# Kernel optimization log

Measured on AMD Instinct MI355X. Metric: run time of the kernel, lower is better.

## Reference

```python
"""Hybrid bidirectional encoder trunk: DEPTH layers, each a macaron sandwich-normalised block

    x = x + 1/2 * PostNorm(SwiGLU_1(PreNorm(x)))
    x = x + PostNorm(W_out [ Fourier-heads(u_A) ; MultiScalePool-groups(u_B) ]),  u = PreNorm(x) W_in
    x = x + 1/2 * PostNorm(SwiGLU_2(PreNorm(x)))

The token-mixing sub-layer uses parallel head groups (Hymba style): ONE combined input
projection W_in whose output columns are split between 4 Fourier heads (FNet-style real part of
the 2-D DFT over (positions, head channels), then a per-head linear map) and 4 pooling groups
(PoolFormer-style centred mean pooling with windows 2/4/8/16 in cumulative-sum form, minus the
token, then a per-group linear map and a learned per-channel scale). Head-group outputs are
concatenated and passed through ONE output projection W_out.

Inputs : x (BATCH, SEQ, D_MODEL) float32, per-layer parameters stacked on a leading DEPTH axis.
Output : (BATCH, SEQ, D_MODEL) float32.
"""
import jax, jax.numpy as jnp
from jax import lax

D_MODEL = 1024
BATCH = 16
SEQ = 2048
DEPTH = 4

D_MIX = D_MODEL
D_FOURIER = D_MIX // 2
D_POOL = D_MIX - D_FOURIER
N_FOURIER_HEADS = 4
FOURIER_HEAD_DIM = D_FOURIER // N_FOURIER_HEADS
POOL_WINDOWS = (2, 4, 8, 16)
N_POOL_GROUPS = len(POOL_WINDOWS)
POOL_GROUP_DIM = D_POOL // N_POOL_GROUPS
D_FF = 128 * ((8 * D_MODEL // 3 + 127) // 128)
EPS = 1e-6


def rms_norm(x, g):
    xf = x.astype(jnp.float32)
    y = xf * lax.rsqrt(jnp.mean(xf * xf, axis=-1, keepdims=True) + EPS)
    return (y * g.astype(jnp.float32)).astype(x.dtype)


def swiglu(h, w_gate, w_up, w_down):
    a = jnp.einsum('bsd,df->bsf', h, w_gate)
    b = jnp.einsum('bsd,df->bsf', h, w_up)
    return jnp.einsum('bsf,fd->bsd', jax.nn.silu(a) * b, w_down)


def fourier_heads(u, w):
    B, S, _ = u.shape
    uh = u.reshape(B, S, N_FOURIER_HEADS, FOURIER_HEAD_DIM).astype(jnp.float32)
    f = jnp.fft.fft2(uh, axes=(1, 3), norm='ortho').real.astype(u.dtype)
    return jnp.einsum('bshc,hcd->bshd', f, w).reshape(B, S, D_FOURIER)


def centred_window_mean(u, radius):
    S = u.shape[1]
    cs = jnp.pad(jnp.cumsum(u, axis=1), ((0, 0), (1, 0), (0, 0)))
    cs = jnp.pad(cs, ((0, 0), (radius, radius), (0, 0)), mode='edge')
    win = cs[:, 2 * radius + 1:2 * radius + 1 + S] - cs[:, :S]
    t = jnp.arange(S)
    count = (jnp.minimum(t + radius, S - 1) - jnp.maximum(t - radius, 0) + 1).astype(jnp.float32)
    return win / count[None, :, None]


def pool_groups(u, w, scale):
    B, S, _ = u.shape
    uf = u.reshape(B, S, N_POOL_GROUPS, POOL_GROUP_DIM).astype(jnp.float32)
    diffs = jnp.stack(
        [centred_window_mean(uf[:, :, g], win // 2) - uf[:, :, g] for g, win in enumerate(POOL_WINDOWS)],
        axis=2).astype(u.dtype)
    y = jnp.einsum('bsgc,gcd->bsgd', diffs, w).reshape(B, S, D_POOL)
    return y * scale


def setup_inputs(seed: int = 0) -> dict:
    key = jax.random.key(seed)
    ks = jax.random.split(key, 24)

    def normal(k, shape, fan_in):
        return jax.random.normal(k, shape, jnp.float32) * (fan_in ** -0.5)

    def gain(k, shape):
        return 1.0 + 0.02 * jax.random.normal(k, shape, jnp.float32)

    L, D, F = DEPTH, D_MODEL, D_FF
    return {
        "x": jax.random.normal(ks[0], (BATCH, SEQ, D), jnp.float32),
        "ffn1_pre_g": gain(ks[1], (L, D)),
        "ffn1_w_gate": normal(ks[2], (L, D, F), D),
        "ffn1_w_up": normal(ks[3], (L, D, F), D),
        "ffn1_w_down": normal(ks[4], (L, F, D), F),
        "ffn1_post_g": gain(ks[5], (L, D)),
        "mix_pre_g": gain(ks[6], (L, D)),
        "w_in": normal(ks[7], (L, D, D_MIX), D),
        "fourier_w": normal(ks[8], (L, N_FOURIER_HEADS, FOURIER_HEAD_DIM, FOURIER_HEAD_DIM), FOURIER_HEAD_DIM),
        "pool_w": normal(ks[9], (L, N_POOL_GROUPS, POOL_GROUP_DIM, POOL_GROUP_DIM), POOL_GROUP_DIM),
        "pool_scale": gain(ks[10], (L, D_POOL)),
        "w_out": normal(ks[11], (L, D_MIX, D), D_MIX),
        "mix_post_g": gain(ks[12], (L, D)),
        "ffn2_pre_g": gain(ks[13], (L, D)),
        "ffn2_w_gate": normal(ks[14], (L, D, F), D),
        "ffn2_w_up": normal(ks[15], (L, D, F), D),
        "ffn2_w_down": normal(ks[16], (L, F, D), F),
        "ffn2_post_g": gain(ks[17], (L, D)),
    }


def reference(x, ffn1_pre_g, ffn1_w_gate, ffn1_w_up, ffn1_w_down, ffn1_post_g,
              mix_pre_g, w_in, fourier_w, pool_w, pool_scale, w_out, mix_post_g,
              ffn2_pre_g, ffn2_w_gate, ffn2_w_up, ffn2_w_down, ffn2_post_g):
    for l in range(DEPTH):
        h = rms_norm(x, ffn1_pre_g[l])
        x = x + 0.5 * rms_norm(swiglu(h, ffn1_w_gate[l], ffn1_w_up[l], ffn1_w_down[l]), ffn1_post_g[l])

        h = rms_norm(x, mix_pre_g[l])
        u = jnp.einsum('bsd,dm->bsm', h, w_in[l])
        y_fourier = fourier_heads(u[..., :D_FOURIER], fourier_w[l])
        y_pool = pool_groups(u[..., D_FOURIER:], pool_w[l], pool_scale[l])
        y = jnp.einsum('bsm,md->bsd', jnp.concatenate([y_fourier, y_pool], axis=-1), w_out[l])
        x = x + rms_norm(y, mix_post_g[l])

        h = rms_norm(x, ffn2_pre_g[l])
        x = x + 0.5 * rms_norm(swiglu(h, ffn2_w_gate[l], ffn2_w_up[l], ffn2_w_down[l]), ffn2_post_g[l])
    return x
```

## Files before the change

kernel.hip:

```cpp
#include <hip/hip_runtime.h>
#include <hip/hip_cooperative_groups.h>
#include <cstdio>
#include <cstdint>
namespace cg = cooperative_groups;

#ifndef GEMM_REPS
#define GEMM_REPS 1
#endif
#ifndef NORM_REPS
#define NORM_REPS 1
#endif
#ifndef POOL_REPS
#define POOL_REPS 1
#endif
#ifndef FOLD_REPS
#define FOLD_REPS 1
#endif
#ifndef PREP_REPS
#define PREP_REPS 1
#endif
#ifndef MULTI_LAUNCH
#define MULTI_LAUNCH 0
#endif

#define LAS __attribute__((address_space(3)))
typedef unsigned short bf16_t;
typedef short bf16x8 __attribute__((ext_vector_type(8)));
typedef float f32x4 __attribute__((ext_vector_type(4)));
typedef unsigned u32x4 __attribute__((ext_vector_type(4)));
typedef unsigned u32x2 __attribute__((ext_vector_type(2)));

__device__ __forceinline__ int tid_opaque() { int t; asm volatile("v_mov_b32 %0, %1" : "=v"(t) : "v"(threadIdx.x)); return t; }

constexpr int NTOK = 32768, DM = 1024, FF = 2816, NL = 4, SEQ = 2048, NB = 16;
constexpr float EPS = 1e-6f;
constexpr int NTHREADS = 512;
constexpr int LDS_STAGE = 131072;
constexpr int LDS_BYTES = LDS_STAGE + 16;

constexpr size_t SZ_WGU = (size_t)NL * 2 * 5632 * 1024 * 2;
constexpr size_t SZ_WD = (size_t)NL * 2 * 1024 * 2816 * 2;
constexpr size_t SZ_WA = (size_t)NL * 1024 * 1024 * 2;
constexpr size_t SZ_WB = (size_t)NL * 512 * 1024 * 2;
constexpr size_t SZ_WO = (size_t)NL * 1024 * 1024 * 2;
constexpr size_t SZ_TM = (size_t)2048 * 2048 * 2;
constexpr size_t SZ_MCS = (size_t)NL * 4 * 128 * 256 * 4;
constexpr size_t SZ_H = (size_t)NTOK * 1024 * 2;
constexpr size_t SZ_Y = (size_t)NTOK * 1024 * 2;
constexpr size_t SZ_HID = (size_t)NTOK * 2816 * 2;
constexpr size_t OFF_WGU = 0;
constexpr size_t OFF_WD = OFF_WGU + SZ_WGU;
constexpr size_t OFF_WA = OFF_WD + SZ_WD;
constexpr size_t OFF_WB = OFF_WA + SZ_WA;
constexpr size_t OFF_WO = OFF_WB + SZ_WB;
constexpr size_t OFF_TM = OFF_WO + SZ_WO;
constexpr size_t OFF_MCS = OFF_TM + SZ_TM;
constexpr size_t OFF_H = OFF_MCS + SZ_MCS;
constexpr size_t OFF_Y = OFF_H + SZ_H;
constexpr size_t OFF_HID = OFF_Y + SZ_Y;
constexpr size_t OFF_PT = OFF_HID;
constexpr size_t SZ_PT = (size_t)NB * 512 * 2048 * 2;
constexpr size_t OFF_Q = OFF_PT + SZ_PT;
constexpr size_t SZ_Q = (size_t)NTOK * 512 * 2;
constexpr size_t OFF_YCAT = OFF_Q + SZ_Q;
constexpr size_t SZ_YCAT = (size_t)NTOK * 1024 * 2;
constexpr size_t OFF_HF = OFF_YCAT;
constexpr size_t SZ_HF = (size_t)2 * NB * 1024 * 1024 * 2;
constexpr size_t OFF_BAR = OFF_HID + SZ_HID;
constexpr size_t SZ_BAR = 16384;
constexpr size_t OFF_NYQ = OFF_BAR + SZ_BAR;
constexpr size_t SZ_NYQ = (size_t)NB * 512 * 4;
constexpr size_t WS_END = OFF_NYQ + SZ_NYQ;
static_assert(OFF_YCAT + SZ_YCAT <= OFF_BAR && OFF_HF + SZ_HF <= OFF_BAR, "alias region");

struct Params { const float* in[18]; float* out; unsigned char* ws; int ph_lo, ph_hi; };

namespace pg8 {
constexpr int BM = 256, BK = 64, HALF = 128, HTB = HALF * BK * 2, STAGE_BYTES = 8 * HTB, NXCD = 8, WGM = 8;
__host__ __device__ __forceinline__ int lds_byte(int r, int c) { const int st = (r >> 4) * 2 + (c >> 5), rr = r & 15, cc = c & 31, ob = rr * 64 + cc * 2; return st * 1024 + (ob ^ (((ob >> 9) & 1) << 5)); }
__host__ __device__ __forceinline__ void stage_rc(int b, int& R, int& C) { const int st = b / 1024, sb = b % 1024, swz = sb ^ (((sb >> 9) & 1) << 5); R = (st >> 1) * 16 + swz / 64; C = (st & 1) * 32 + (swz % 64) / 2; }
__host__ __device__ __forceinline__ int perm32(int rho) { const int n = rho >> 4, i = rho & 15; return 8 * (i >> 2) + 4 * n + (i & 3); }

struct Unit { int pm, pn; };
struct Gemm { const bf16_t* A; const bf16_t* Bt; int M, N, K; };

struct Order {
    int nM, nN, nwg, G, c, mode;
    __device__ void init(int M, int N, int G_, int c_, int mode_) { nM = M / BM; nN = N / BM; nwg = (mode_ == 2) ? 256 : nM * nN; G = G_; c = c_; mode = mode_; }
    __device__ bool next(int i, Unit& u) const {
        const long L = (long)i * G + c; if (L >= nwg) return false;
        if (mode == 1) { const int xcd = (int)L & 7, j = (int)L >> 3; const int b = 2 * xcd + (j >> 4); u.pn = b * 2 + ((j >> 3) & 1); u.pm = j & 7; return true; }
        if (mode == 2) { const int uu = ((int)L & 7) * 32 + ((int)L >> 3), part = uu >> 7, j = uu & 127; u.pm = part * 2 + (j & 1); u.pn = part * 64 + (j >> 1); return true; }
        int wgid = (int)L; { const int q = nwg / NXCD, r = nwg % NXCD, xcd = wgid % NXCD, off = wgid / NXCD; wgid = (xcd < r ? xcd * (q + 1) : r * (q + 1) + (xcd - r) * q) + off; }
        const int nig = WGM * nN, gid = wgid / nig, fm = gid * WGM, gsz = (nM - fm) < WGM ? (nM - fm) : WGM;
        u.pm = fm + ((wgid % nig) % gsz); u.pn = (wgid % nig) / gsz; return true;
    }
    __device__ __forceinline__ void a_ready(const Unit&) const {}
    __device__ __forceinline__ void done(const Unit&) const {}
};

__device__ __forceinline__ unsigned cvt_pk_bf16(float lo, float hi) { unsigned r; asm volatile("v_cvt_pk_bf16_f32 %0, %1, %2" : "=v"(r) : "v"(lo), "v"(hi)); return r; }

struct EpiMap {
    static constexpr bool PERM = true, AFTER_DRAIN = false;
    bf16_t* O; int ldc; int mode; int dry; const float* nyq;
    __device__ __forceinline__ void operator()(const f32x4 (&acc)[2][2][4][2], const Unit& u, int wr, int wc, int fr, int fq) const {
        if (dry) return;
        size_t tb; int ld = ldc;
        if (mode == 0) tb = (size_t)u.pm * 256 * (size_t)ldc + (size_t)u.pn * 256;
        else if (mode == 1) { const int pnl = u.pn & 63; tb = ((size_t)((pnl >> 2) * 512 + (u.pm & 1) * 256)) * 2048 + (size_t)((u.pm >> 1) * 1024 + (pnl & 3) * 256); ld = 2048; }
        else { tb = ((size_t)((u.pn >> 1) * 2048 + u.pm * 256)) * 1024 + (size_t)((u.pn & 1) * 256); ld = 1024; }
        bf16_t* base = O + tb + (size_t)(wr * 64 + fr) * ld + wc * 32 + 8 * fq;
#pragma unroll
        for (int ai = 0; ai < 2; ++ai)
#pragma unroll
            for (int m = 0; m < 4; ++m) { bf16_t* rowp = base + (size_t)(ai * HALF + m * 16) * ld;
#pragma unroll
                for (int bj = 0; bj < 2; ++bj) { f32x4 v0 = acc[ai][bj][m][0], v1 = acc[ai][bj][m][1];
                    if (mode == 2) { const float* q = nyq + (u.pn >> 1) * 512 + (u.pn & 1) * 256 + bj * HALF + wc * 32 + 8 * fq; const float sg = (fr & 1) ? (-1.0f / 512.0f) : (1.0f / 512.0f);
                        v0 += *(const f32x4*)q * sg; v1 += *(const f32x4*)(q + 4) * sg; }
                    u32x4 w; w.x = cvt_pk_bf16(v0[0], v0[1]); w.y = cvt_pk_bf16(v0[2], v0[3]); w.z = cvt_pk_bf16(v1[0], v1[1]); w.w = cvt_pk_bf16(v1[2], v1[3]);
                    *(u32x4*)(rowp + bj * HALF) = w; } }
    }
};
__device__ __forceinline__ float silu_mul(float a, float b) { return a * __builtin_amdgcn_rcpf(1.0f + __expf(-a)) * b; }
struct EpiSwiGLU {
    static constexpr bool PERM = true, AFTER_DRAIN = false;
    bf16_t* O; int dry;
    __device__ __forceinline__ void operator()(const f32x4 (&acc)[2][2][4][2], const Unit& u, int wr, int wc, int fr, int fq) const {
        if (dry) return;
        bf16_t* base = O + (size_t)(u.pm * 256 + wr * 64 + fr) * FF + u.pn * 128 + wc * 32 + 8 * fq;
#pragma unroll
        for (int ai = 0; ai < 2; ++ai)
#pragma unroll
            for (int m = 0; m < 4; ++m) { bf16_t* rowp = base + (size_t)(ai * HALF + m * 16) * FF;
                const f32x4 g0 = acc[ai][0][m][0], g1 = acc[ai][0][m][1], u0 = acc[ai][1][m][0], u1 = acc[ai][1][m][1];
                u32x4 w; w.x = cvt_pk_bf16(silu_mul(g0[0], u0[0]), silu_mul(g0[1], u0[1])); w.y = cvt_pk_bf16(silu_mul(g0[2], u0[2]), silu_mul(g0[3], u0[3]));
                w.z = cvt_pk_bf16(silu_mul(g1[0], u1[0]), silu_mul(g1[1], u1[1])); w.w = cvt_pk_bf16(silu_mul(g1[2], u1[2]), silu_mul(g1[3], u1[3]));
                *(u32x4*)rowp = w; }
    }
};

template <class Epi, class Sched, bool ALIGN_EPI = false, bool SP2 = false>
__device__ __forceinline__ void gemm_phase(LAS unsigned char* lds, const Gemm g, const Sched& S, const Epi& E) {
    const int tid = tid_opaque(), wid = __builtin_amdgcn_readfirstlane(tid >> 6), lane = tid & 63, wr = wid >> 2, wc = wid & 3, fr = lane & 15, fq = lane >> 4;
    const int K = g.K, nt = K / BK;
    unsigned voffA[2], voffB[2];
#pragma unroll
    for (int i = 0; i < 2; ++i) { int R, C; stage_rc(tid * 16 + i * 8192, R, C); const int Rb = Epi::PERM ? ((R & ~31) + perm32(R & 31)) : R;
        voffA[i] = (unsigned)(R * K + C) * 2u; voffB[i] = (unsigned)(Rb * K + C) * 2u; }
    const size_t kstep = (size_t)(BK * 2);
    const size_t hstep = (size_t)HALF * K * 2;
    const size_t tstep = 2 * hstep;
    const unsigned ldsw = (unsigned)wid * 1024u;
    const int aoff = lds_byte(wr * 64 + fr, fq * 8), boff = lds_byte(wc * 32 + fr, fq * 8);
#define PG8_SA(b, h) (((b) * 2 + (h)) * HTB)
#define PG8_SB(b, h) ((4 + (b) * 2 + (h)) * HTB)
#define PG8_STAGE(bufoff, gbase, voff) do { _Pragma("unroll") for (int _i = 0; _i < 2; ++_i) \
        __builtin_amdgcn_global_load_lds((const unsigned*)((const char*)(gbase) + (voff)[_i]), (LAS unsigned*)(lds + (bufoff) + ldsw + _i * 8192), 16, 0, 0); } while (0)
#define PG8_LDA(dst, b, h) do { _Pragma("unroll") for (int m = 0; m < 4; ++m) _Pragma("unroll") for (int k = 0; k < 2; ++k) dst[m][k] = *(const LAS bf16x8*)(lds + PG8_SA(b, h) + aoff + m * 2048 + k * 1024); } while (0)
#define PG8_LDB(dst, b, h) do { _Pragma("unroll") for (int n = 0; n < 2; ++n) _Pragma("unroll") for (int k = 0; k < 2; ++k) dst[n][k] = *(const LAS bf16x8*)(lds + PG8_SB(b, h) + boff + n * 2048 + k * 1024); } while (0)
#define PG8_MMA(ai, bj, At, Bt) do { __builtin_amdgcn_s_setprio(1); _Pragma("unroll") for (int m = 0; m < 4; ++m) _Pragma("unroll") for (int n = 0; n < 2; ++n) _Pragma("unroll") for (int k = 0; k < 2; ++k) \
        acc[ai][bj][m][n] = __builtin_amdgcn_mfma_f32_16x16x32_bf16(Bt[n][k], At[m][k], acc[ai][bj][m][n], 0, 0, 0); __builtin_amdgcn_s_setprio(0); } while (0)
#define PG8_WAIT_V(n) asm volatile("s_waitcnt vmcnt(" #n ")" ::: "memory")
#define PG8_WAIT_L(n) asm volatile("s_waitcnt lgkmcnt(" #n ")" ::: "memory")
#define PG8_BAR __builtin_amdgcn_s_barrier()
#define PG8_SCHED __builtin_amdgcn_sched_barrier(0)
    Unit cur, nxt; int ui = 0;
    if (!S.next(0, cur)) return;
    f32x4 acc[2][2][4][2];
#pragma unroll
    for (int a = 0; a < 2; ++a)
#pragma unroll
        for (int b = 0; b < 2; ++b)
#pragma unroll
            for (int m = 0; m < 4; ++m)
#pragma unroll
                for (int n = 0; n < 2; ++n) acc[a][b][m][n] = (f32x4){0.f, 0.f, 0.f, 0.f};
    bf16x8 At[4][2], B0[2][2], B1[2][2];
    const char* cA = (const char*)g.A + (size_t)cur.pm * tstep; const char* cB = (const char*)g.Bt + (size_t)cur.pn * tstep;
    S.a_ready(cur);
    if constexpr (SP2) {
        PG8_STAGE(PG8_SB(0, 0), cB, voffB); PG8_STAGE(PG8_SB(0, 1), cB + hstep, voffB); PG8_STAGE(PG8_SA(0, 0), cA, voffA); PG8_STAGE(PG8_SA(0, 1), cA + hstep, voffA);
        if (wr == 1) PG8_BAR;
        PG8_WAIT_V(2); PG8_BAR;
        PG8_STAGE(PG8_SB(1, 0), cB + kstep, voffB); PG8_STAGE(PG8_SA(1, 0), cA + kstep, voffA); PG8_STAGE(PG8_SB(1, 1), cB + hstep + kstep, voffB);
        PG8_WAIT_V(6); PG8_BAR;
    } else {
        PG8_STAGE(PG8_SB(0, 0), cB, voffB); PG8_STAGE(PG8_SA(0, 0), cA, voffA); PG8_STAGE(PG8_SB(0, 1), cB + hstep, voffB); PG8_STAGE(PG8_SA(0, 1), cA + hstep, voffA);
        if (wr == 1) PG8_BAR;
        PG8_WAIT_V(4); PG8_BAR;
        PG8_STAGE(PG8_SB(1, 0), cB + kstep, voffB); PG8_STAGE(PG8_SA(1, 0), cA + kstep, voffA); PG8_STAGE(PG8_SB(1, 1), cB + hstep + kstep, voffB);
        PG8_WAIT_V(6); PG8_BAR;
    }
    for (;;) {
        const bool has_next = S.next(ui + 1, nxt);
        const char* nA = has_next ? (const char*)g.A + (size_t)nxt.pm * tstep : cA; const char* nB = has_next ? (const char*)g.Bt + (size_t)nxt.pn * tstep : cB;
        for (int t = 0; t < nt; t += 2) {
            const bool last = (t == nt - 2);
            const char* a1 = cA + (size_t)(t + 1) * kstep;
            const char* a2 = last ? nA : cA + (size_t)(t + 2) * kstep; const char* b2 = last ? nB : cB + (size_t)(t + 2) * kstep;
            const char* a3 = a2 + kstep; const char* b3 = b2 + kstep;
            if (last && has_next) S.a_ready(nxt);
            if constexpr (SP2) {
            PG8_LDB(B0, 0, 0); PG8_LDB(B1, 0, 1); PG8_SCHED; PG8_LDA(At, 0, 0); PG8_STAGE(PG8_SA(1, 1), a1 + hstep, voffA);
            PG8_WAIT_V(8); PG8_WAIT_L(0); PG8_BAR; PG8_MMA(0, 0, At, B0); PG8_MMA(0, 1, At, B1); PG8_BAR; PG8_SCHED;
            PG8_LDA(At, 0, 1); PG8_STAGE(PG8_SB(0, 0), b2, voffB); PG8_STAGE(PG8_SB(0, 1), b2 + hstep, voffB); PG8_STAGE(PG8_SA(0, 0), a2, voffA);
            PG8_WAIT_V(8); PG8_WAIT_L(0); PG8_BAR; PG8_MMA(1, 0, At, B0); PG8_MMA(1, 1, At, B1); PG8_BAR; PG8_SCHED;
            PG8_LDB(B0, 1, 0); PG8_LDB(B1, 1, 1); PG8_SCHED; PG8_LDA(At, 1, 0); PG8_STAGE(PG8_SA(0, 1), a2 + hstep, voffA);
            PG8_WAIT_V(8); PG8_WAIT_L(0); PG8_BAR; PG8_MMA(0, 0, At, B0); PG8_MMA(0, 1, At, B1); PG8_BAR; PG8_SCHED;
            PG8_LDA(At, 1, 1); PG8_STAGE(PG8_SB(1, 0), b3, voffB); PG8_STAGE(PG8_SB(1, 1), b3 + hstep, voffB); PG8_STAGE(PG8_SA(1, 0), a3, voffA);
            PG8_WAIT_V(8); PG8_WAIT_L(0); PG8_BAR; PG8_MMA(1, 0, At, B0); PG8_MMA(1, 1, At, B1); PG8_BAR; PG8_SCHED;
            } else {
            PG8_LDB(B0, 0, 0); PG8_SCHED; PG8_LDA(At, 0, 0); PG8_STAGE(PG8_SA(1, 1), a1 + hstep, voffA);
            PG8_WAIT_L(8); PG8_BAR; PG8_WAIT_L(0); PG8_MMA(0, 0, At, B0); PG8_BAR; PG8_SCHED;
            PG8_LDB(B1, 0, 1); PG8_STAGE(PG8_SB(0, 0), b2, voffB);
            PG8_BAR; PG8_WAIT_L(0); PG8_MMA(0, 1, At, B1); PG8_BAR;
            PG8_LDA(At, 0, 1); PG8_STAGE(PG8_SA(0, 0), a2, voffA);
            PG8_BAR; PG8_WAIT_L(0); PG8_MMA(1, 0, At, B0); PG8_BAR; PG8_SCHED;
            PG8_STAGE(PG8_SB(0, 1), b2 + hstep, voffB);
            PG8_WAIT_V(6); PG8_BAR; PG8_MMA(1, 1, At, B1); PG8_BAR;
            PG8_LDB(B0, 1, 0); PG8_SCHED; PG8_LDA(At, 1, 0); PG8_STAGE(PG8_SA(0, 1), a2 + hstep, voffA);
            PG8_WAIT_L(8); PG8_BAR; PG8_WAIT_L(0); PG8_MMA(0, 0, At, B0); PG8_BAR; PG8_SCHED;
            PG8_LDB(B1, 1, 1); PG8_STAGE(PG8_SB(1, 0), b3, voffB);
            PG8_BAR; PG8_WAIT_L(0); PG8_MMA(0, 1, At, B1); PG8_BAR;
            PG8_LDA(At, 1, 1); PG8_STAGE(PG8_SA(1, 0), a3, voffA);
            PG8_BAR; PG8_WAIT_L(0); PG8_MMA(1, 0, At, B0); PG8_BAR; PG8_SCHED;
            PG8_STAGE(PG8_SB(1, 1), b3 + hstep, voffB);
            PG8_WAIT_V(6); PG8_BAR; PG8_MMA(1, 1, At, B1); PG8_BAR;
            }
        }
        if constexpr (ALIGN_EPI) { if (wr == 0) PG8_BAR; }
        if constexpr (!Epi::AFTER_DRAIN) { E(acc, cur, wr, wc, fr, fq); S.done(cur); }
        if (!has_next) break;
#pragma unroll
        for (int a = 0; a < 2; ++a)
#pragma unroll
            for (int b = 0; b < 2; ++b)
#pragma unroll
                for (int m = 0; m < 4; ++m)
#pragma unroll
                    for (int n = 0; n < 2; ++n) acc[a][b][m][n] = (f32x4){0.f, 0.f, 0.f, 0.f};
        cur = nxt; cA = nA; cB = nB; ++ui;
        if constexpr (ALIGN_EPI) { if (wr == 1) PG8_BAR; }
    }
    PG8_WAIT_V(0);
    if constexpr (!ALIGN_EPI) { if (wr == 0) PG8_BAR; }
    PG8_BAR;
#undef PG8_SA
#undef PG8_SB
#undef PG8_STAGE
#undef PG8_LDA
#undef PG8_LDB
#undef PG8_MMA
#undef PG8_WAIT_V
#undef PG8_WAIT_L
#undef PG8_BAR
#undef PG8_SCHED
}
}

__device__ __forceinline__ float wave_sum(float v) {
    v += __shfl_xor(v, 32); v += __shfl_xor(v, 16); v += __shfl_xor(v, 8); v += __shfl_xor(v, 4); v += __shfl_xor(v, 2); v += __shfl_xor(v, 1); return v;
}
__device__ __forceinline__ float bf_lo(unsigned u) { return __uint_as_float(u << 16); }
__device__ __forceinline__ float bf_hi(unsigned u) { return __uint_as_float(u & 0xffff0000u); }

struct NormRows { f32x4 x0[4], x1[4]; u32x2 y0[4], y1[4]; };
__device__ __forceinline__ void norm_rows_of(int q, bool fold, int& r0, int& r1) {
    if (fold) { const int b = q >> 10, k = q & 1023; r0 = b * SEQ + k; r1 = b * SEQ + (k == 0 ? SEQ / 2 : SEQ - k); }
    else { r0 = q; r1 = q + NTOK / 2; }
}
__device__ __forceinline__ void norm_load(NormRows& r, const bf16_t* y, const float* xin, int r0, int r1, int lane, bool has_y) {
    const size_t o0 = (size_t)r0 * DM + lane * 4, o1 = (size_t)r1 * DM + lane * 4;
#pragma unroll
    for (int j = 0; j < 4; ++j) { r.x0[j] = __builtin_nontemporal_load((const f32x4*)(xin + o0 + 256 * j)); r.x1[j] = __builtin_nontemporal_load((const f32x4*)(xin + o1 + 256 * j)); }
    if (has_y) {
#pragma unroll
        for (int j = 0; j < 4; ++j) { r.y0[j] = __builtin_nontemporal_load((const u32x2*)(y + o0 + 256 * j)); r.y1[j] = __builtin_nontemporal_load((const u32x2*)(y + o1 + 256 * j)); }
    }
}
__device__ __forceinline__ void norm_phase(const bf16_t* y, const float* xin, float* xout, bf16_t* h, bf16_t* hf, const float* gpost, const float* gpre, float coef, int G) {
    const int tid = tid_opaque(); const int lane = tid & 63, wid = tid >> 6;
    const int gw = blockIdx.x * 8 + wid, nw = G * 8;
    const bool has_y = (y != nullptr), has_h = (h != nullptr), fold = (hf != nullptr);
    f32x4 gp[4], gq[4];
#pragma unroll
    for (int j = 0; j < 4; ++j) {
        gp[j] = has_y ? *(const f32x4*)(gpost + lane * 4 + 256 * j) : (f32x4){0.f, 0.f, 0.f, 0.f};
        gq[j] = has_h ? *(const f32x4*)(gpre + lane * 4 + 256 * j) : (f32x4){0.f, 0.f, 0.f, 0.f};
    }
    NormRows cur, nxt;
    int r0, r1;
    if (gw < NTOK / 2) { norm_rows_of(gw, fold, r0, r1); norm_load(cur, y, xin, r0, r1, lane, has_y); }
    for (int q = gw; q < NTOK / 2; q += nw) {
        norm_rows_of(q, fold, r0, r1);
        if (q + nw < NTOK / 2) { int n0, n1; norm_rows_of(q + nw, fold, n0, n1); norm_load(nxt, y, xin, n0, n1, lane, has_y); }
        const size_t o0 = (size_t)r0 * DM + lane * 4, o1 = (size_t)r1 * DM + lane * 4;
        f32x4 x0[4], x1[4];
#pragma unroll
        for (int j = 0; j < 4; ++j) { x0[j] = cur.x0[j]; x1[j] = cur.x1[j]; }
        if (has_y) {
            f32x4 v0[4], v1[4]; float s0 = 0.f, s1 = 0.f;
#pragma unroll
            for (int j = 0; j < 4; ++j) {
                v0[j] = (f32x4){bf_lo(cur.y0[j].x), bf_hi(cur.y0[j].x), bf_lo(cur.y0[j].y), bf_hi(cur.y0[j].y)};
                v1[j] = (f32x4){bf_lo(cur.y1[j].x), bf_hi(cur.y1[j].x), bf_lo(cur.y1[j].y), bf_hi(cur.y1[j].y)};
                s0 += (v0[j][0] * v0[j][0] + v0[j][1] * v0[j][1]) + (v0[j][2] * v0[j][2] + v0[j][3] * v0[j][3]);
                s1 += (v1[j][0] * v1[j][0] + v1[j][1] * v1[j][1]) + (v1[j][2] * v1[j][2] + v1[j][3] * v1[j][3]);
            }
            s0 = wave_sum(s0); s1 = wave_sum(s1);
            const float c0 = coef * rsqrtf(s0 * (1.0f / DM) + EPS), c1 = coef * rsqrtf(s1 * (1.0f / DM) + EPS);
#pragma unroll
            for (int j = 0; j < 4; ++j) { x0[j] += v0[j] * gp[j] * c0; x1[j] += v1[j] * gp[j] * c1; }
        }
#pragma unroll
        for (int j = 0; j < 4; ++j) { *(f32x4*)(xout + o0 + 256 * j) = x0[j]; *(f32x4*)(xout + o1 + 256 * j) = x1[j]; }
        if (has_h) {
            float s0 = 0.f, s1 = 0.f;
#pragma unroll
            for (int j = 0; j < 4; ++j) {
                s0 += (x0[j][0] * x0[j][0] + x0[j][1] * x0[j][1]) + (x0[j][2] * x0[j][2] + x0[j][3] * x0[j][3]);
                s1 += (x1[j][0] * x1[j][0] + x1[j][1] * x1[j][1]) + (x1[j][2] * x1[j][2] + x1[j][3] * x1[j][3]);
            }
            s0 = wave_sum(s0); s1 = wave_sum(s1);
            const float c0 = rsqrtf(s0 * (1.0f / DM) + EPS), c1 = rsqrtf(s1 * (1.0f / DM) + EPS);
            const int kf = q & 1023; const float fs = (kf == 0) ? 0.f : 1.f;
            const size_t oe = ((size_t)(q >> 10) * 1024 + kf) * DM + lane * 4, oo = oe + (size_t)NB * 1024 * DM;
#pragma unroll
            for (int j = 0; j < 4; ++j) {
                const f32x4 a = x0[j] * gq[j] * c0, b = x1[j] * gq[j] * c1;
                u32x2 wa, wb; wa.x = pg8::cvt_pk_bf16(a[0], a[1]); wa.y = pg8::cvt_pk_bf16(a[2], a[3]); wb.x = pg8::cvt_pk_bf16(b[0], b[1]); wb.y = pg8::cvt_pk_bf16(b[2], b[3]);
                *(u32x2*)(h + o0 + 256 * j) = wa; *(u32x2*)(h + o1 + 256 * j) = wb;
                if (fold) { const f32x4 e = a + b * fs, o = (a - b) * fs;
                    u32x2 we, wo; we.x = pg8::cvt_pk_bf16(e[0], e[1]); we.y = pg8::cvt_pk_bf16(e[2], e[3]); wo.x = pg8::cvt_pk_bf16(o[0], o[1]); wo.y = pg8::cvt_pk_bf16(o[2], o[3]);
                    *(u32x2*)(hf + oe + 256 * j) = we; *(u32x2*)(hf + oo + 256 * j) = wo; }
            }
        }
        cur = nxt;
    }
}

__device__ __forceinline__ void transpose_phase(const Params& p, LAS unsigned char* lds, int G) {
    LAS float* T = (LAS float*)lds;
    const int tid = tid_opaque();
    constexpr int TPL = 4480;
    const int nrounds = NL * TPL / 4;
    bf16_t* WGU = (bf16_t*)(p.ws + OFF_WGU); bf16_t* WD = (bf16_t*)(p.ws + OFF_WD); bf16_t* WO = (bf16_t*)(p.ws + OFF_WO);
    for (int R = blockIdx.x; R < nrounds; R += G) {
        const int ti0 = R * 4, l = ti0 / TPL, r = ti0 % TPL; int m = r / 704; if (m > 6) m = 6; const int t0 = r - m * 704;
        const float* src; int N, tn; bf16_t* dst; int ldd, kind;
        if (m == 0) { src = p.in[2] + (size_t)l * 1024 * 2816; N = 2816; tn = 44; dst = WGU + (size_t)(l * 2 + 0) * 5632 * 1024; ldd = 1024; kind = 0; }
        else if (m == 1) { src = p.in[3] + (size_t)l * 1024 * 2816; N = 2816; tn = 44; dst = WGU + (size_t)(l * 2 + 0) * 5632 * 1024; ldd = 1024; kind = 1; }
        else if (m == 2) { src = p.in[4] + (size_t)l * 2816 * 1024; N = 1024; tn = 16; dst = WD + (size_t)(l * 2 + 0) * 1024 * 2816; ldd = 2816; kind = 2; }
        else if (m == 3) { src = p.in[14] + (size_t)l * 1024 * 2816; N = 2816; tn = 44; dst = WGU + (size_t)(l * 2 + 1) * 5632 * 1024; ldd = 1024; kind = 0; }
        else if (m == 4) { src = p.in[15] + (size_t)l * 1024 * 2816; N = 2816; tn = 44; dst = WGU + (size_t)(l * 2 + 1) * 5632 * 1024; ldd = 1024; kind = 1; }
        else if (m == 5) { src = p.in[16] + (size_t)l * 2816 * 1024; N = 1024; tn = 16; dst = WD + (size_t)(l * 2 + 1) * 1024 * 2816; ldd = 2816; kind = 2; }
        else { src = p.in[11] + (size_t)l * 1024 * 1024; N = 1024; tn = 16; dst = WO + (size_t)l * 1024 * 1024; ldd = 1024; kind = 2; }
        f32x4 v[4][2];
#pragma unroll
        for (int q = 0; q < 4; ++q) { const int t = t0 + q, kt = t / tn, ntile = t - kt * tn;
#pragma unroll
            for (int i = 0; i < 2; ++i) v[q][i] = *(const f32x4*)(src + (size_t)(kt * 64 + (tid >> 4) + 32 * i) * N + ntile * 64 + (tid & 15) * 4); }
#pragma unroll
        for (int q = 0; q < 4; ++q)
#pragma unroll
            for (int i = 0; i < 2; ++i) { LAS float* d = T + q * 4160 + ((tid >> 4) + 32 * i) * 65 + (tid & 15) * 4; d[0] = v[q][i][0]; d[1] = v[q][i][1]; d[2] = v[q][i][2]; d[3] = v[q][i][3]; }
        __syncthreads();
#pragma unroll
        for (int q = 0; q < 4; ++q) { const int t = t0 + q, kt = t / tn, ntile = t - kt * tn;
            const int nl = tid >> 3, k8 = (tid & 7) * 8; const int n = ntile * 64 + nl;
            const int drow = (kind == 2) ? n : ((n >> 7) * 256 + (n & 127) + (kind == 1 ? 128 : 0));
            const LAS float* s = T + q * 4160 + k8 * 65 + nl;
            u32x4 w; w.x = pg8::cvt_pk_bf16(s[0], s[65]); w.y = pg8::cvt_pk_bf16(s[130], s[195]); w.z = pg8::cvt_pk_bf16(s[260], s[325]); w.w = pg8::cvt_pk_bf16(s[390], s[455]);
            *(u32x4*)(dst + (size_t)drow * ldd + kt * 64 + k8) = w; }
        __syncthreads();
    }
}

__device__ __forceinline__ void tm_phase(const Params& p, int G) {
    bf16_t* TM = (bf16_t*)(p.ws + OFF_TM);
    const int total = 2048 * 2048 / 8; const int tid = tid_opaque();
    for (int e = blockIdx.x * NTHREADS + tid; e < total; e += G * NTHREADS) {
        const int s = e >> 8, k0 = (e & 255) * 8; float v[8];
#pragma unroll
        for (int j = 0; j < 8; ++j) { const int k = k0 + j, kk = k & 1023; const int ph = (s * kk) & 2047; const float a = (float)ph * (1.0f / 1024.0f);
            v[j] = (k < 1024) ? cospif(a) * (1.0f / 512.0f) : -sinpif(a) * (1.0f / 512.0f); }
        u32x4 w; w.x = pg8::cvt_pk_bf16(v[0], v[1]); w.y = pg8::cvt_pk_bf16(v[2], v[3]); w.z = pg8::cvt_pk_bf16(v[4], v[5]); w.w = pg8::cvt_pk_bf16(v[6], v[7]);
        *(u32x4*)(TM + (size_t)e * 8) = w;
    }
}

__device__ __forceinline__ void nyq_phase(const bf16_t* WA, const bf16_t* H, float* nyq, int G) {
    const int tid = tid_opaque(), lane = tid & 63, wid = tid >> 6;
    for (int t = blockIdx.x * 8 + wid; t < NB * 512; t += G * 8) {
        const int b = t >> 9, n = t & 511;
        const bf16_t* w = WA + (size_t)n * 1024 + lane * 8; const bf16_t* h = H + ((size_t)b * SEQ + 1024) * 1024 + lane * 8;
        float acc = 0.f;
#pragma unroll
        for (int j = 0; j < 2; ++j) { const u32x4 a = *(const u32x4*)(w + 512 * j), c = *(const u32x4*)(h + 512 * j);
            acc += bf_lo(a.x) * bf_lo(c.x) + bf_hi(a.x) * bf_hi(c.x) + bf_lo(a.y) * bf_lo(c.y) + bf_hi(a.y) * bf_hi(c.y) + bf_lo(a.z) * bf_lo(c.z) + bf_hi(a.z) * bf_hi(c.z) + bf_lo(a.w) * bf_lo(c.w) + bf_hi(a.w) * bf_hi(c.w); }
        acc = wave_sum(acc);
        if (lane == 0) nyq[t] = acc;
    }
}

__device__ __forceinline__ void mcs_phase(const Params& p, LAS unsigned char* lds, int G) {
    LAS float* tab = (LAS float*)lds;
    const int tid = tid_opaque();
    if (tid < 128) { const float a = (float)tid * (1.0f / 64.0f); tab[tid] = cospif(a); tab[128 + tid] = sinpif(a); }
    __syncthreads();
    float* MCS = (float*)(p.ws + OFF_MCS); const float* fw = p.in[8];
    const int total = NL * 4 * 128 * 256;
    for (int e = blockIdx.x * NTHREADS + tid; e < total; e += G * NTHREADS) {
        const int col = e & 255, c = (e >> 8) & 127, lh = e >> 15; const int part = col >> 7, d = col & 127;
        const float* w = fw + (size_t)lh * 128 * 128 + d; float acc = 0.f;
        for (int k = 0; k < 128; ++k) acc += tab[part * 128 + ((c * k) & 127)] * w[(size_t)k * 128];
        MCS[e] = acc;
    }
    __syncthreads();
}

__device__ __forceinline__ void fold_phase(const Params& p, LAS unsigned char* lds, int G) {
    LAS float* Wt = (LAS float*)lds;
    LAS float* Mt = (LAS float*)(lds + 64 * 132 * 4);
    const int tid = tid_opaque();
    const float* MCS = (const float*)(p.ws + OFF_MCS);
    bf16_t* WA = (bf16_t*)(p.ws + OFF_WA); bf16_t* WB = (bf16_t*)(p.ws + OFF_WB);
    const int nitems = NL * 24 * 16;
    for (int it = blockIdx.x; it < nitems; it += G) {
        const int kb = it & 15, ch = (it >> 4) % 24, l = (it >> 4) / 24;
        const float* win = p.in[7] + (size_t)l * 1024 * 1024;
        const float* msrc; int ldm, wcol; bf16_t* dst; const float* scl = nullptr;
        if (ch < 16) { const int h = ch >> 2, cc = ch & 3; msrc = MCS + (size_t)(l * 4 + h) * 128 * 256 + cc * 64; ldm = 256; wcol = h * 128;
            dst = WA + ((size_t)l * 1024 + (cc >> 1) * 512 + h * 128 + (cc & 1) * 64) * 1024; }
        else { const int g = (ch - 16) >> 1, d0 = ((ch - 16) & 1) * 64; msrc = p.in[9] + (size_t)(l * 4 + g) * 128 * 128 + d0; ldm = 128; wcol = 512 + g * 128;
            dst = WB + ((size_t)l * 512 + g * 128 + d0) * 1024; scl = p.in[10] + (size_t)l * 512 + g * 128 + d0; }
#pragma unroll
        for (int i = 0; i < 4; ++i) { const int kk = (tid >> 5) + 16 * i, c4 = (tid & 31) * 4;
            *(LAS f32x4*)(Wt + kk * 132 + c4) = *(const f32x4*)(win + (size_t)(kb * 64 + kk) * 1024 + wcol + c4); }
#pragma unroll
        for (int i = 0; i < 4; ++i) { const int c = (tid >> 4) + 32 * i, j4 = (tid & 15) * 4;
            f32x4 mv = *(const f32x4*)(msrc + (size_t)c * ldm + j4);
            if (scl) mv *= *(const f32x4*)(scl + j4);
            *(LAS f32x4*)(Mt + c * 64 + j4) = mv; }
        __syncthreads();
        const int j = tid & 63, k8 = (tid >> 6) * 8;
        float acc[8];
#pragma unroll
        for (int q = 0; q < 8; ++q) acc[q] = 0.f;
        for (int c4 = 0; c4 < 32; ++c4) {
            const float m0 = Mt[(c4 * 4 + 0) * 64 + j], m1 = Mt[(c4 * 4 + 1) * 64 + j], m2 = Mt[(c4 * 4 + 2) * 64 + j], m3 = Mt[(c4 * 4 + 3) * 64 + j];
#pragma unroll
            for (int q = 0; q < 8; ++q) { const f32x4 w = *(const LAS f32x4*)(Wt + (k8 + q) * 132 + c4 * 4); acc[q] += (w[0] * m0 + w[1] * m1) + (w[2] * m2 + w[3] * m3); }
        }
        u32x4 w; w.x = pg8::cvt_pk_bf16(acc[0], acc[1]); w.y = pg8::cvt_pk_bf16(acc[2], acc[3]); w.z = pg8::cvt_pk_bf16(acc[4], acc[5]); w.w = pg8::cvt_pk_bf16(acc[6], acc[7]);
        *(u32x4*)(dst + (size_t)j * 1024 + kb * 64 + k8) = w;
        __syncthreads();
    }
}

template <int R> __device__ __forceinline__ void pool_group(const LAS unsigned char* tile, int tl, int s, int g, int c16, bf16_t* orow) {
    float a[8];
#pragma unroll
    for (int q = 0; q < 8; ++q) a[q] = 0.f;
    const LAS unsigned char* base = tile + (tl + 8 - R) * 1024 + g * 256 + c16 * 16;
    u32x4 c;
#pragma unroll
    for (int j = 0; j <= 2 * R; ++j) { const u32x4 v = *(const LAS u32x4*)(base + j * 1024); if (j == R) c = v;
        a[0] += bf_lo(v.x); a[1] += bf_hi(v.x); a[2] += bf_lo(v.y); a[3] += bf_hi(v.y); a[4] += bf_lo(v.z); a[5] += bf_hi(v.z); a[6] += bf_lo(v.w); a[7] += bf_hi(v.w); }
    const int lo = (s - R < 0) ? 0 : s - R, hi = (s + R > SEQ - 1) ? SEQ - 1 : s + R;
    const float inv = 1.0f / (float)(hi - lo + 1);
    u32x4 w; w.x = pg8::cvt_pk_bf16(a[0] * inv - bf_lo(c.x), a[1] * inv - bf_hi(c.x)); w.y = pg8::cvt_pk_bf16(a[2] * inv - bf_lo(c.y), a[3] * inv - bf_hi(c.y));
    w.z = pg8::cvt_pk_bf16(a[4] * inv - bf_lo(c.z), a[5] * inv - bf_hi(c.z)); w.w = pg8::cvt_pk_bf16(a[6] * inv - bf_lo(c.w), a[7] * inv - bf_hi(c.w));
    *(u32x4*)(orow + g * 128 + c16 * 8) = w;
}
__device__ __forceinline__ void pool_load(u32x4 (&v)[6], const bf16_t* Q, int ti, int tid) {
    const int b = ti >> 6, s0 = (ti & 63) * 32;
#pragma unroll
    for (int k = 0; k < 6; ++k) { const int id = tid + 512 * k, row = id >> 6, c = id & 63, s = s0 - 8 + row;
        v[k] = (s >= 0 && s < SEQ) ? *(const u32x4*)(Q + ((size_t)(b * SEQ + s)) * 512 + c * 8) : (u32x4){0u, 0u, 0u, 0u}; }
}
__device__ __forceinline__ void pool_phase(const Params& p, LAS unsigned char* lds, int G) {
    const bf16_t* Q = (const bf16_t*)(p.ws + OFF_Q); bf16_t* YC = (bf16_t*)(p.ws + OFF_YCAT);
    const int tid = tid_opaque(), lane = tid & 63, wid = tid >> 6;
    const int ntiles = NTOK / 32;
    u32x4 v[6];
    if ((int)blockIdx.x < ntiles) pool_load(v, Q, blockIdx.x, tid);
    for (int ti = blockIdx.x; ti < ntiles; ti += G) {
#pragma unroll
        for (int k = 0; k < 6; ++k) *(LAS u32x4*)(lds + (size_t)(tid + 512 * k) * 16) = v[k];
        __syncthreads();
        if (ti + G < ntiles) pool_load(v, Q, ti + G, tid);
        const int b = ti >> 6, s0 = (ti & 63) * 32, tl = wid * 4 + (lane >> 4), c16 = lane & 15, s = s0 + tl;
        bf16_t* orow = YC + ((size_t)(b * SEQ + s)) * 1024 + 512;
        pool_group<1>(lds, tl, s, 0, c16, orow); pool_group<2>(lds, tl, s, 1, c16, orow); pool_group<4>(lds, tl, s, 2, c16, orow); pool_group<8>(lds, tl, s, 3, c16, orow);
        __syncthreads();
    }
}

#define XB_TMO      128
#define XB_XCNT(j)  (256  + 64 * (j))
#define XB_XSUB(j)  (1280 + 64 * (j))
#define XB_XGEN(j)  (2304 + 64 * (j))
#define XB_TOP      3328
#define XB_TOPGEN   3392
#define XCD_BAR_WORDS 3456
#define XB_SPIN_CAP (1u << 22)
__device__ __forceinline__ unsigned xb_ld(unsigned* p)              { return __hip_atomic_load(p, __ATOMIC_RELAXED, __HIP_MEMORY_SCOPE_AGENT); }
__device__ __forceinline__ unsigned xb_add(unsigned* p, unsigned v) { return __hip_atomic_fetch_add(p, v, __ATOMIC_RELAXED, __HIP_MEMORY_SCOPE_AGENT); }
__device__ __forceinline__ unsigned xb_xcc_id() { return (unsigned)__builtin_amdgcn_s_getreg((3 << 11) | 20) & 0xFu; }
#define XB_SPIN(cond, bar) do { unsigned _sp = 0; while (cond) { __builtin_amdgcn_s_sleep(1); \
    if ((++_sp & 255u) == 0u) { if (xb_ld(&(bar)[XB_TMO])) break; if (_sp > XB_SPIN_CAP) { atomicAdd(&(bar)[XB_TMO], 1u); break; } } } } while (0)
struct XcdBarrier { unsigned* bar; unsigned x; volatile LAS unsigned* st; };
__device__ __forceinline__ XcdBarrier xcd_barrier_post(unsigned* bar, volatile LAS unsigned* st) {
    XcdBarrier b; b.bar = bar; b.x = xb_xcc_id(); b.st = st;
    if (threadIdx.x == 0) (void)xb_add(&bar[XB_XCNT(b.x)], 1u);
    return b;
}
__device__ __forceinline__ void xcd_barrier_complete(unsigned* bar, unsigned x, unsigned& nloc, unsigned& nx) {
    const unsigned G = gridDim.x * gridDim.y * gridDim.z;
    unsigned sum, cnt, mine, sp = 0u;
    for (;;) {
        sum = 0u; cnt = 0u; mine = 0u;
#pragma unroll
        for (unsigned j = 0; j < 16; ++j) { const unsigned c = xb_ld(&bar[XB_XCNT(j)]); sum += c; cnt += (c > 0u) ? 1u : 0u; mine = (j == x) ? c : mine; }
        if (sum == G) break;
        __builtin_amdgcn_s_sleep(1);
        if ((++sp & 255u) == 0u) { if (xb_ld(&bar[XB_TMO])) break; if (sp > XB_SPIN_CAP) { atomicAdd(&bar[XB_TMO], 1u); break; } }
    }
    nloc = mine > 0u ? mine : 1u; nx = cnt > 0u ? cnt : 1u;
}
__device__ __forceinline__ void xcd_barrier(const XcdBarrier& b) {
    asm volatile("s_waitcnt vmcnt(0)" ::: "memory");
    __syncthreads();
    if (threadIdx.x == 0) {
        unsigned* bar = b.bar;
        __builtin_amdgcn_s_waitcnt(0);
        unsigned nloc = b.st[0], nx = b.st[1];
        if (nloc == 0u) { xcd_barrier_complete(bar, b.x, nloc, nx); b.st[0] = nloc; b.st[1] = nx; }
        const unsigned old = xb_add(&bar[XB_XSUB(b.x)], 1u);
        const unsigned gen = old / nloc;
        if (old + 1u == (gen + 1u) * nloc) {
            __builtin_amdgcn_fence(__ATOMIC_RELEASE, "agent");
            asm volatile("s_waitcnt vmcnt(0)" ::: "memory");
            const unsigned og = xb_add(&bar[XB_TOP], 1u);
            const unsigned tg = og / nx;
            if (og + 1u == (tg + 1u) * nx) xb_add(&bar[XB_TOPGEN], 1u);
            else XB_SPIN(xb_ld(&bar[XB_TOPGEN]) == tg, bar);
            __builtin_amdgcn_fence(__ATOMIC_ACQUIRE, "agent");
            xb_add(&bar[XB_XGEN(b.x)], 1u);
            asm volatile("s_waitcnt vmcnt(0)" ::: "memory");
        } else {
            XB_SPIN(xb_ld(&bar[XB_XGEN(b.x)]) == gen, bar);
            __builtin_amdgcn_fence(__ATOMIC_ACQUIRE, "agent");
            asm volatile("s_waitcnt vmcnt(0)" ::: "memory");
        }
    }
    __syncthreads();
}

constexpr int NPHASES = 2 + NL * 10;
__global__ void __launch_bounds__(NTHREADS, 2) fwd_kernel(Params p) {
    extern __shared__ __attribute__((aligned(16))) unsigned char lds_raw[];
    LAS unsigned char* lds = (LAS unsigned char*)lds_raw;
    cg::grid_group grid = cg::this_grid();
    const int G = gridDim.x;
    volatile LAS unsigned* bst = (volatile LAS unsigned*)(lds + LDS_STAGE);
    if (threadIdx.x == 0) { bst[0] = 0u; bst[1] = 0u; }
    __syncthreads();
    XcdBarrier xbar = xcd_barrier_post((unsigned*)(p.ws + OFF_BAR), bst);
    bf16_t* WGU = (bf16_t*)(p.ws + OFF_WGU); bf16_t* WD = (bf16_t*)(p.ws + OFF_WD); bf16_t* WA = (bf16_t*)(p.ws + OFF_WA); bf16_t* WB = (bf16_t*)(p.ws + OFF_WB);
    bf16_t* WO = (bf16_t*)(p.ws + OFF_WO); bf16_t* TM = (bf16_t*)(p.ws + OFF_TM); bf16_t* H = (bf16_t*)(p.ws + OFF_H); bf16_t* Y = (bf16_t*)(p.ws + OFF_Y);
    bf16_t* HID = (bf16_t*)(p.ws + OFF_HID); bf16_t* PT = (bf16_t*)(p.ws + OFF_PT); bf16_t* Q = (bf16_t*)(p.ws + OFF_Q); bf16_t* YC = (bf16_t*)(p.ws + OFF_YCAT);
    bf16_t* HF = (bf16_t*)(p.ws + OFF_HF); float* NYQ = (float*)(p.ws + OFF_NYQ);

    for (int ph = p.ph_lo; ph < p.ph_hi; ++ph) {
        if (ph > p.ph_lo) { if (ph == p.ph_lo + 1) grid.sync(); else xcd_barrier(xbar); }
        if (ph == 0) {
            for (int rep = 0; rep < PREP_REPS; ++rep) {
            transpose_phase(p, lds, G);
            tm_phase(p, G);
            mcs_phase(p, lds, G);
            }
            norm_phase(nullptr, p.in[0], p.out, H, nullptr, nullptr, p.in[1], 0.f, G);
            continue;
        }
        if (ph == 1) { for (int rep = 0; rep < FOLD_REPS; ++rep) fold_phase(p, lds, G); continue; }
        const int l = (ph - 2) / 10, s = (ph - 2) % 10;
        if (s == 0 || s == 7) {
            const int f = (s == 7);
            pg8::Gemm g{H, WGU + (size_t)(l * 2 + f) * 5632 * 1024, NTOK, 5632, 1024};
            pg8::Order S; S.init(NTOK, 5632, G, (int)blockIdx.x, 0);
            pg8::EpiSwiGLU E{HID, 0};
            for (int rep = 0; rep < GEMM_REPS; ++rep) { E.dry = (rep > 0 && p.ph_lo >= 0); pg8::gemm_phase<pg8::EpiSwiGLU, pg8::Order, true, true>(lds, g, S, E); }
        } else if (s == 2 || s == 6 || s == 9) {
            const float* gpost = (s == 2 ? p.in[5] : s == 6 ? p.in[12] : p.in[17]) + (size_t)l * DM;
            const float* gpre = (s == 2 ? p.in[6] + (size_t)l * DM : s == 6 ? p.in[13] + (size_t)l * DM : p.in[1] + (size_t)(l + 1) * DM);
            const bool fin = (s == 9 && l == NL - 1);
            norm_phase(Y, p.out, p.out, fin ? nullptr : H, s == 2 ? HF : nullptr, gpost, gpre, s == 6 ? 1.0f : 0.5f, G);
        } else {
            const int nsub = (s == 3) ? 2 : 1;
            if (s == 3) nyq_phase(WA + (size_t)l * 1024 * 1024, H, NYQ, G);
            for (int sub = 0; sub < nsub; ++sub) {
                pg8::Gemm g; pg8::Order S; pg8::EpiMap E;
                if (s == 1 || s == 8) { const int f = (s == 8); g = pg8::Gemm{HID, WD + (size_t)(l * 2 + f) * 1024 * 2816, NTOK, 1024, 2816}; S.init(NTOK, 1024, G, (int)blockIdx.x, 0); E = pg8::EpiMap{Y, 1024, 0, 0, nullptr}; }
                else if (s == 3 && sub == 0) { g = pg8::Gemm{WA + (size_t)l * 1024 * 1024, HF, 1024, NTOK, 1024}; S.init(1024, NTOK, G, (int)blockIdx.x, 2); E = pg8::EpiMap{PT, 2048, 1, 0, nullptr}; }
                else if (s == 3) { g = pg8::Gemm{H, WB + (size_t)l * 512 * 1024, NTOK, 512, 1024}; S.init(NTOK, 512, G, (int)blockIdx.x, 0); E = pg8::EpiMap{Q, 512, 0, 0, nullptr}; }
                else if (s == 4) { g = pg8::Gemm{TM, PT, 2048, 8192, 2048}; S.init(2048, 8192, G, (int)blockIdx.x, 1); E = pg8::EpiMap{YC, 1024, 2, 0, NYQ}; }
                else { g = pg8::Gemm{YC, WO + (size_t)l * 1024 * 1024, NTOK, 1024, 1024}; S.init(NTOK, 1024, G, (int)blockIdx.x, 0); E = pg8::EpiMap{Y, 1024, 0, 0, nullptr}; }
                for (int rep = 0; rep < GEMM_REPS; ++rep) { E.dry = (rep > 0 && p.ph_lo >= 0); pg8::gemm_phase<pg8::EpiMap, pg8::Order, true, true>(lds, g, S, E); }
            }
            if (s == 4) for (int rep = 0; rep < POOL_REPS; ++rep) pool_phase(p, lds, G);
        }
    }
}

extern "C" void kernel_launch(void* const* d_in, const int* in_sizes, int n_in, void* d_out, int out_size, void* d_ws, size_t ws_size, hipStream_t stream) {
    static int grid = 0;
    if (grid == 0) {
        if (n_in != 18 || out_size != NTOK * DM || ws_size < WS_END) { fprintf(stderr, "kernel_launch: unexpected shapes (n_in %d out %d ws %zu need %zu)\n", n_in, out_size, ws_size, (size_t)WS_END); grid = -1; return; }
        int dev = 0, cus = 0, per_cu = 0;
        hipGetDevice(&dev); hipDeviceGetAttribute(&cus, hipDeviceAttributeMultiprocessorCount, dev);
        if (hipFuncSetAttribute((const void*)fwd_kernel, hipFuncAttributeMaxDynamicSharedMemorySize, LDS_BYTES) != hipSuccess) { fprintf(stderr, "kernel_launch: hipFuncSetAttribute failed\n"); grid = -1; return; }
        if (hipOccupancyMaxActiveBlocksPerMultiprocessor(&per_cu, (const void*)fwd_kernel, NTHREADS, LDS_BYTES) != hipSuccess || per_cu < 1) { fprintf(stderr, "kernel_launch: occupancy query says %d\n", per_cu); per_cu = 1; }
        (void)hipGetLastError();
        grid = cus * per_cu;
        fprintf(stderr, "kernel_launch: grid %d (cus %d x %d)\n", grid, cus, per_cu);
    }
    if (grid < 0) return;
    if (hipMemsetAsync((char*)d_ws + OFF_BAR, 0, SZ_BAR, stream) != hipSuccess) { fprintf(stderr, "kernel_launch: memset failed\n"); return; }
    Params p{};
    for (int i = 0; i < 18; ++i) p.in[i] = (const float*)d_in[i];
    p.out = (float*)d_out; p.ws = (unsigned char*)d_ws;
#if MULTI_LAUNCH
    for (int ph = 0; ph < NPHASES; ++ph) { p.ph_lo = ph; p.ph_hi = ph + 1; hipLaunchKernelGGL(fwd_kernel, dim3(grid), dim3(NTHREADS), LDS_BYTES, stream, p); }
#else
    p.ph_lo = 0; p.ph_hi = NPHASES;
    void* args[] = {&p};
    hipError_t e = hipLaunchCooperativeKernel((const void*)fwd_kernel, dim3(grid), dim3(NTHREADS), args, LDS_BYTES, stream);
    if (e != hipSuccess) fprintf(stderr, "kernel_launch: cooperative launch failed: %s (grid %d)\n", hipGetErrorString(e), grid);
#endif
}
```

Measured before the change: 6.016 ms.

## Keep per-batch work XCD-local and use XCD-local barriers for mixing phases

Remaps work items in the norm, nyq, Fourier GEMM, pool and epilogue phases so that each XCD handles a fixed subset of batches. When a census confirms a uniform 256-block grid with 32 blocks per XCD, most phase transitions after the fold use a 32-block barrier within one XCD instead of a grid-wide one. PT/Q/YC scratch buffers are rebased into per-XCD slices. It also software-pipelines the weight transpose loads, widens the fold tile to 128 K with a 4x4 register tile, and lowers the SwiGLU GEMM WGM to 4. The main risk is subtle cross-XCD dependency bugs if some phase still reads data produced on another XCD.

```diff
diff --git a/kernel.hip b/kernel.hip
--- a/kernel.hip
+++ b/kernel.hip
@@ -15,6 +15,12 @@
 #endif
 #ifndef FOLD_REPS
 #define FOLD_REPS 1
+#endif
+#ifndef G1_WGM
+#define G1_WGM 4
+#endif
+#ifndef XCD_LOCAL
+#define XCD_LOCAL 1
 #endif
 #ifndef PREP_REPS
 #define PREP_REPS 1
@@ -67,7 +73,7 @@
 constexpr size_t OFF_HF = OFF_YCAT;
 constexpr size_t SZ_HF = (size_t)2 * NB * 1024 * 1024 * 2;
 constexpr size_t OFF_BAR = OFF_HID + SZ_HID;
-constexpr size_t SZ_BAR = 16384;
+constexpr size_t SZ_BAR = 32768;
 constexpr size_t OFF_NYQ = OFF_BAR + SZ_BAR;
 constexpr size_t SZ_NYQ = (size_t)NB * 512 * 4;
 constexpr size_t WS_END = OFF_NYQ + SZ_NYQ;
@@ -85,14 +91,14 @@
 struct Gemm { const bf16_t* A; const bf16_t* Bt; int M, N, K; };
 
 struct Order {
-    int nM, nN, nwg, G, c, mode;
-    __device__ void init(int M, int N, int G_, int c_, int mode_) { nM = M / BM; nN = N / BM; nwg = (mode_ == 2) ? 256 : nM * nN; G = G_; c = c_; mode = mode_; }
+    int nM, nN, nwg, G, c, mode, wgm;
+    __device__ void init(int M, int N, int G_, int c_, int mode_, int wgm_ = WGM) { nM = M / BM; nN = N / BM; nwg = (mode_ == 2) ? 256 : nM * nN; G = G_; c = c_; mode = mode_; wgm = wgm_; }
     __device__ bool next(int i, Unit& u) const {
         const long L = (long)i * G + c; if (L >= nwg) return false;
         if (mode == 1) { const int xcd = (int)L & 7, j = (int)L >> 3; const int b = 2 * xcd + (j >> 4); u.pn = b * 2 + ((j >> 3) & 1); u.pm = j & 7; return true; }
-        if (mode == 2) { const int uu = ((int)L & 7) * 32 + ((int)L >> 3), part = uu >> 7, j = uu & 127; u.pm = part * 2 + (j & 1); u.pn = part * 64 + (j >> 1); return true; }
+        if (mode == 2) { const int x = (int)L & 7, i = (int)L >> 3, part = i >> 4, b = 2 * x + ((i >> 3) & 1); u.pm = part * 2 + (i & 1); u.pn = b * 8 + part * 4 + ((i >> 1) & 3); return true; }
         int wgid = (int)L; { const int q = nwg / NXCD, r = nwg % NXCD, xcd = wgid % NXCD, off = wgid / NXCD; wgid = (xcd < r ? xcd * (q + 1) : r * (q + 1) + (xcd - r) * q) + off; }
-        const int nig = WGM * nN, gid = wgid / nig, fm = gid * WGM, gsz = (nM - fm) < WGM ? (nM - fm) : WGM;
+        const int nig = wgm * nN, gid = wgid / nig, fm = gid * wgm, gsz = (nM - fm) < wgm ? (nM - fm) : wgm;
         u.pm = fm + ((wgid % nig) % gsz); u.pn = (wgid % nig) / gsz; return true;
     }
     __device__ __forceinline__ void a_ready(const Unit&) const {}
@@ -108,7 +114,7 @@
         if (dry) return;
         size_t tb; int ld = ldc;
         if (mode == 0) tb = (size_t)u.pm * 256 * (size_t)ldc + (size_t)u.pn * 256;
-        else if (mode == 1) { const int pnl = u.pn & 63; tb = ((size_t)((pnl >> 2) * 512 + (u.pm & 1) * 256)) * 2048 + (size_t)((u.pm >> 1) * 1024 + (pnl & 3) * 256); ld = 2048; }
+        else if (mode == 1) { tb = ((size_t)((u.pn >> 3) * 512 + (u.pm & 1) * 256)) * 2048 + (size_t)((u.pm >> 1) * 1024 + (u.pn & 3) * 256); ld = 2048; }
         else { tb = ((size_t)((u.pn >> 1) * 2048 + u.pm * 256)) * 1024 + (size_t)((u.pn & 1) * 256); ld = 1024; }
         bf16_t* base = O + tb + (size_t)(wr * 64 + fr) * ld + wc * 32 + 8 * fq;
 #pragma unroll
@@ -267,9 +273,9 @@
 __device__ __forceinline__ float bf_hi(unsigned u) { return __uint_as_float(u & 0xffff0000u); }
 
 struct NormRows { f32x4 x0[4], x1[4]; u32x2 y0[4], y1[4]; };
-__device__ __forceinline__ void norm_rows_of(int q, bool fold, int& r0, int& r1) {
-    if (fold) { const int b = q >> 10, k = q & 1023; r0 = b * SEQ + k; r1 = b * SEQ + (k == 0 ? SEQ / 2 : SEQ - k); }
-    else { r0 = q; r1 = q + NTOK / 2; }
+__device__ __forceinline__ void norm_rows_of(int qq, int& bk, int& r0, int& r1) {
+    const int x = (qq >> 3) & 7, pl = ((qq >> 6) << 3) | (qq & 7), b = 2 * x + (pl >> 10), k = pl & 1023;
+    bk = b * 1024 + k; r0 = b * SEQ + k; r1 = b * SEQ + (k == 0 ? SEQ / 2 : SEQ - k);
 }
 __device__ __forceinline__ void norm_load(NormRows& r, const bf16_t* y, const float* xin, int r0, int r1, int lane, bool has_y) {
     const size_t o0 = (size_t)r0 * DM + lane * 4, o1 = (size_t)r1 * DM + lane * 4;
@@ -280,9 +286,9 @@
         for (int j = 0; j < 4; ++j) { r.y0[j] = __builtin_nontemporal_load((const u32x2*)(y + o0 + 256 * j)); r.y1[j] = __builtin_nontemporal_load((const u32x2*)(y + o1 + 256 * j)); }
     }
 }
-__device__ __forceinline__ void norm_phase(const bf16_t* y, const float* xin, float* xout, bf16_t* h, bf16_t* hf, const float* gpost, const float* gpre, float coef, int G) {
+__device__ __forceinline__ void norm_phase(const bf16_t* y, const float* xin, float* xout, bf16_t* h, bf16_t* hf, const float* gpost, const float* gpre, float coef, int G, int c) {
     const int tid = tid_opaque(); const int lane = tid & 63, wid = tid >> 6;
-    const int gw = blockIdx.x * 8 + wid, nw = G * 8;
+    const int gw = c * 8 + wid, nw = G * 8;
     const bool has_y = (y != nullptr), has_h = (h != nullptr), fold = (hf != nullptr);
     f32x4 gp[4], gq[4];
 #pragma unroll
@@ -291,11 +297,11 @@
         gq[j] = has_h ? *(const f32x4*)(gpre + lane * 4 + 256 * j) : (f32x4){0.f, 0.f, 0.f, 0.f};
     }
     NormRows cur, nxt;
-    int r0, r1;
-    if (gw < NTOK / 2) { norm_rows_of(gw, fold, r0, r1); norm_load(cur, y, xin, r0, r1, lane, has_y); }
+    int r0, r1, bk;
+    if (gw < NTOK / 2) { norm_rows_of(gw, bk, r0, r1); norm_load(cur, y, xin, r0, r1, lane, has_y); }
     for (int q = gw; q < NTOK / 2; q += nw) {
-        norm_rows_of(q, fold, r0, r1);
-        if (q + nw < NTOK / 2) { int n0, n1; norm_rows_of(q + nw, fold, n0, n1); norm_load(nxt, y, xin, n0, n1, lane, has_y); }
+        norm_rows_of(q, bk, r0, r1);
+        if (q + nw < NTOK / 2) { int n0, n1, nb; norm_rows_of(q + nw, nb, n0, n1); norm_load(nxt, y, xin, n0, n1, lane, has_y); }
         const size_t o0 = (size_t)r0 * DM + lane * 4, o1 = (size_t)r1 * DM + lane * 4;
         f32x4 x0[4], x1[4];
 #pragma unroll
@@ -325,8 +331,8 @@
             }
             s0 = wave_sum(s0); s1 = wave_sum(s1);
             const float c0 = rsqrtf(s0 * (1.0f / DM) + EPS), c1 = rsqrtf(s1 * (1.0f / DM) + EPS);
-            const int kf = q & 1023; const float fs = (kf == 0) ? 0.f : 1.f;
-            const size_t oe = ((size_t)(q >> 10) * 1024 + kf) * DM + lane * 4, oo = oe + (size_t)NB * 1024 * DM;
+            const float fs = ((bk & 1023) == 0) ? 0.f : 1.f;
+            const size_t oe = ((size_t)(bk >> 10) * 2048 + (bk & 1023)) * DM + lane * 4, oo = oe + (size_t)1024 * DM;
 #pragma unroll
             for (int j = 0; j < 4; ++j) {
                 const f32x4 a = x0[j] * gq[j] * c0, b = x1[j] * gq[j] * c1;
@@ -341,40 +347,51 @@
     }
 }
 
+struct TrJob { const float* src; bf16_t* dst; int N, tn, ldd, kind, t0; };
+__device__ __forceinline__ TrJob tr_decode(const Params& p, int R) {
+    constexpr int TPL = 4480;
+    bf16_t* WGU = (bf16_t*)(p.ws + OFF_WGU); bf16_t* WD = (bf16_t*)(p.ws + OFF_WD); bf16_t* WO = (bf16_t*)(p.ws + OFF_WO);
+    const int ti0 = R * 4, l = ti0 / TPL, r = ti0 % TPL; int m = r / 704; if (m > 6) m = 6;
+    TrJob j; j.t0 = r - m * 704;
+    if (m == 0) { j.src = p.in[2] + (size_t)l * 1024 * 2816; j.N = 2816; j.tn = 44; j.dst = WGU + (size_t)(l * 2 + 0) * 5632 * 1024; j.ldd = 1024; j.kind = 0; }
+    else if (m == 1) { j.src = p.in[3] + (size_t)l * 1024 * 2816; j.N = 2816; j.tn = 44; j.dst = WGU + (size_t)(l * 2 + 0) * 5632 * 1024; j.ldd = 1024; j.kind = 1; }
+    else if (m == 2) { j.src = p.in[4] + (size_t)l * 2816 * 1024; j.N = 1024; j.tn = 16; j.dst = WD + (size_t)(l * 2 + 0) * 1024 * 2816; j.ldd = 2816; j.kind = 2; }
+    else if (m == 3) { j.src = p.in[14] + (size_t)l * 1024 * 2816; j.N = 2816; j.tn = 44; j.dst = WGU + (size_t)(l * 2 + 1) * 5632 * 1024; j.ldd = 1024; j.kind = 0; }
+    else if (m == 4) { j.src = p.in[15] + (size_t)l * 1024 * 2816; j.N = 2816; j.tn = 44; j.dst = WGU + (size_t)(l * 2 + 1) * 5632 * 1024; j.ldd = 1024; j.kind = 1; }
+    else if (m == 5) { j.src = p.in[16] + (size_t)l * 2816 * 1024; j.N = 1024; j.tn = 16; j.dst = WD + (size_t)(l * 2 + 1) * 1024 * 2816; j.ldd = 2816; j.kind = 2; }
+    else { j.src = p.in[11] + (size_t)l * 1024 * 1024; j.N = 1024; j.tn = 16; j.dst = WO + (size_t)l * 1024 * 1024; j.ldd = 1024; j.kind = 2; }
+    return j;
+}
+__device__ __forceinline__ void tr_load(f32x4 (&v)[4][2], const TrJob& j, int tid) {
+#pragma unroll
+    for (int q = 0; q < 4; ++q) { const int t = j.t0 + q, kt = t / j.tn, ntile = t - kt * j.tn;
+#pragma unroll
+        for (int i = 0; i < 2; ++i) v[q][i] = __builtin_nontemporal_load((const f32x4*)(j.src + (size_t)(kt * 64 + (tid >> 4) + 32 * i) * j.N + ntile * 64 + (tid & 15) * 4)); }
+}
 __device__ __forceinline__ void transpose_phase(const Params& p, LAS unsigned char* lds, int G) {
     LAS float* T = (LAS float*)lds;
     const int tid = tid_opaque();
-    constexpr int TPL = 4480;
-    const int nrounds = NL * TPL / 4;
-    bf16_t* WGU = (bf16_t*)(p.ws + OFF_WGU); bf16_t* WD = (bf16_t*)(p.ws + OFF_WD); bf16_t* WO = (bf16_t*)(p.ws + OFF_WO);
+    const int nrounds = NL * 4480 / 4;
+    f32x4 v[4][2];
+    TrJob cur, nxt;
+    if ((int)blockIdx.x < nrounds) { cur = tr_decode(p, blockIdx.x); tr_load(v, cur, tid); }
     for (int R = blockIdx.x; R < nrounds; R += G) {
-        const int ti0 = R * 4, l = ti0 / TPL, r = ti0 % TPL; int m = r / 704; if (m > 6) m = 6; const int t0 = r - m * 704;
-        const float* src; int N, tn; bf16_t* dst; int ldd, kind;
-        if (m == 0) { src = p.in[2] + (size_t)l * 1024 * 2816; N = 2816; tn = 44; dst = WGU + (size_t)(l * 2 + 0) * 5632 * 1024; ldd = 1024; kind = 0; }
-        else if (m == 1) { src = p.in[3] + (size_t)l * 1024 * 2816; N = 2816; tn = 44; dst = WGU + (size_t)(l * 2 + 0) * 5632 * 1024; ldd = 1024; kind = 1; }
-        else if (m == 2) { src = p.in[4] + (size_t)l * 2816 * 1024; N = 1024; tn = 16; dst = WD + (size_t)(l * 2 + 0) * 1024 * 2816; ldd = 2816; kind = 2; }
-        else if (m == 3) { src = p.in[14] + (size_t)l * 1024 * 2816; N = 2816; tn = 44; dst = WGU + (size_t)(l * 2 + 1) * 5632 * 1024; ldd = 1024; kind = 0; }
-        else if (m == 4) { src = p.in[15] + (size_t)l * 1024 * 2816; N = 2816; tn = 44; dst = WGU + (size_t)(l * 2 + 1) * 5632 * 1024; ldd = 1024; kind = 1; }
-        else if (m == 5) { src = p.in[16] + (size_t)l * 2816 * 1024; N = 1024; tn = 16; dst = WD + (size_t)(l * 2 + 1) * 1024 * 2816; ldd = 2816; kind = 2; }
-        else { src = p.in[11] + (size_t)l * 1024 * 1024; N = 1024; tn = 16; dst = WO + (size_t)l * 1024 * 1024; ldd = 1024; kind = 2; }
-        f32x4 v[4][2];
-#pragma unroll
-        for (int q = 0; q < 4; ++q) { const int t = t0 + q, kt = t / tn, ntile = t - kt * tn;
-#pragma unroll
-            for (int i = 0; i < 2; ++i) v[q][i] = *(const f32x4*)(src + (size_t)(kt * 64 + (tid >> 4) + 32 * i) * N + ntile * 64 + (tid & 15) * 4); }
 #pragma unroll
         for (int q = 0; q < 4; ++q)
 #pragma unroll
             for (int i = 0; i < 2; ++i) { LAS float* d = T + q * 4160 + ((tid >> 4) + 32 * i) * 65 + (tid & 15) * 4; d[0] = v[q][i][0]; d[1] = v[q][i][1]; d[2] = v[q][i][2]; d[3] = v[q][i][3]; }
         __syncthreads();
-#pragma unroll
-        for (int q = 0; q < 4; ++q) { const int t = t0 + q, kt = t / tn, ntile = t - kt * tn;
+        nxt = cur;
+        if (R + G < nrounds) { nxt = tr_decode(p, R + G); tr_load(v, nxt, tid); }
+#pragma unroll
+        for (int q = 0; q < 4; ++q) { const int t = cur.t0 + q, kt = t / cur.tn, ntile = t - kt * cur.tn;
             const int nl = tid >> 3, k8 = (tid & 7) * 8; const int n = ntile * 64 + nl;
-            const int drow = (kind == 2) ? n : ((n >> 7) * 256 + (n & 127) + (kind == 1 ? 128 : 0));
+            const int drow = (cur.kind == 2) ? n : ((n >> 7) * 256 + (n & 127) + (cur.kind == 1 ? 128 : 0));
             const LAS float* s = T + q * 4160 + k8 * 65 + nl;
             u32x4 w; w.x = pg8::cvt_pk_bf16(s[0], s[65]); w.y = pg8::cvt_pk_bf16(s[130], s[195]); w.z = pg8::cvt_pk_bf16(s[260], s[325]); w.w = pg8::cvt_pk_bf16(s[390], s[455]);
-            *(u32x4*)(dst + (size_t)drow * ldd + kt * 64 + k8) = w; }
+            *(u32x4*)(cur.dst + (size_t)drow * cur.ldd + kt * 64 + k8) = w; }
         __syncthreads();
+        cur = nxt;
     }
 }
 
@@ -391,10 +408,10 @@
     }
 }
 
-__device__ __forceinline__ void nyq_phase(const bf16_t* WA, const bf16_t* H, float* nyq, int G) {
+__device__ __forceinline__ void nyq_phase(const bf16_t* WA, const bf16_t* H, float* nyq, int G, int c) {
     const int tid = tid_opaque(), lane = tid & 63, wid = tid >> 6;
-    for (int t = blockIdx.x * 8 + wid; t < NB * 512; t += G * 8) {
-        const int b = t >> 9, n = t & 511;
+    for (int tt = c * 8 + wid; tt < NB * 512; tt += G * 8) {
+        const int x = (tt >> 3) & 7, tl = ((tt >> 6) << 3) | (tt & 7), b = 2 * x + (tl >> 9), n = tl & 511, t = b * 512 + n;
         const bf16_t* w = WA + (size_t)n * 1024 + lane * 8; const bf16_t* h = H + ((size_t)b * SEQ + 1024) * 1024 + lane * 8;
         float acc = 0.f;
 #pragma unroll
@@ -423,13 +440,13 @@
 
 __device__ __forceinline__ void fold_phase(const Params& p, LAS unsigned char* lds, int G) {
     LAS float* Wt = (LAS float*)lds;
-    LAS float* Mt = (LAS float*)(lds + 64 * 132 * 4);
+    LAS float* Mt = (LAS float*)(lds + 128 * 132 * 4);
     const int tid = tid_opaque();
     const float* MCS = (const float*)(p.ws + OFF_MCS);
     bf16_t* WA = (bf16_t*)(p.ws + OFF_WA); bf16_t* WB = (bf16_t*)(p.ws + OFF_WB);
-    const int nitems = NL * 24 * 16;
+    const int nitems = NL * 24 * 8;
     for (int it = blockIdx.x; it < nitems; it += G) {
-        const int kb = it & 15, ch = (it >> 4) % 24, l = (it >> 4) / 24;
+        const int kb = it & 7, ch = (it >> 3) % 24, l = (it >> 3) / 24;
         const float* win = p.in[7] + (size_t)l * 1024 * 1024;
         const float* msrc; int ldm, wcol; bf16_t* dst; const float* scl = nullptr;
         if (ch < 16) { const int h = ch >> 2, cc = ch & 3; msrc = MCS + (size_t)(l * 4 + h) * 128 * 256 + cc * 64; ldm = 256; wcol = h * 128;
@@ -437,25 +454,27 @@
         else { const int g = (ch - 16) >> 1, d0 = ((ch - 16) & 1) * 64; msrc = p.in[9] + (size_t)(l * 4 + g) * 128 * 128 + d0; ldm = 128; wcol = 512 + g * 128;
             dst = WB + ((size_t)l * 512 + g * 128 + d0) * 1024; scl = p.in[10] + (size_t)l * 512 + g * 128 + d0; }
 #pragma unroll
-        for (int i = 0; i < 4; ++i) { const int kk = (tid >> 5) + 16 * i, c4 = (tid & 31) * 4;
-            *(LAS f32x4*)(Wt + kk * 132 + c4) = *(const f32x4*)(win + (size_t)(kb * 64 + kk) * 1024 + wcol + c4); }
+        for (int i = 0; i < 8; ++i) { const int kk = (tid >> 5) + 16 * i, c4 = (tid & 31) * 4;
+            *(LAS f32x4*)(Wt + kk * 132 + c4) = *(const f32x4*)(win + (size_t)(kb * 128 + kk) * 1024 + wcol + c4); }
 #pragma unroll
         for (int i = 0; i < 4; ++i) { const int c = (tid >> 4) + 32 * i, j4 = (tid & 15) * 4;
             f32x4 mv = *(const f32x4*)(msrc + (size_t)c * ldm + j4);
             if (scl) mv *= *(const f32x4*)(scl + j4);
             *(LAS f32x4*)(Mt + c * 64 + j4) = mv; }
         __syncthreads();
-        const int j = tid & 63, k8 = (tid >> 6) * 8;
-        float acc[8];
-#pragma unroll
-        for (int q = 0; q < 8; ++q) acc[q] = 0.f;
+        const int j4 = (tid & 15) * 4, k4 = (tid >> 4) * 4;
+        f32x4 acc[4];
+#pragma unroll
+        for (int q = 0; q < 4; ++q) acc[q] = (f32x4){0.f, 0.f, 0.f, 0.f};
         for (int c4 = 0; c4 < 32; ++c4) {
-            const float m0 = Mt[(c4 * 4 + 0) * 64 + j], m1 = Mt[(c4 * 4 + 1) * 64 + j], m2 = Mt[(c4 * 4 + 2) * 64 + j], m3 = Mt[(c4 * 4 + 3) * 64 + j];
-#pragma unroll
-            for (int q = 0; q < 8; ++q) { const f32x4 w = *(const LAS f32x4*)(Wt + (k8 + q) * 132 + c4 * 4); acc[q] += (w[0] * m0 + w[1] * m1) + (w[2] * m2 + w[3] * m3); }
+            const f32x4 m0 = *(const LAS f32x4*)(Mt + (c4 * 4 + 0) * 64 + j4), m1 = *(const LAS f32x4*)(Mt + (c4 * 4 + 1) * 64 + j4);
+            const f32x4 m2 = *(const LAS f32x4*)(Mt + (c4 * 4 + 2) * 64 + j4), m3 = *(const LAS f32x4*)(Mt + (c4 * 4 + 3) * 64 + j4);
+#pragma unroll
+            for (int q = 0; q < 4; ++q) { const f32x4 w = *(const LAS f32x4*)(Wt + (k4 + q) * 132 + c4 * 4); acc[q] += (m0 * w[0] + m1 * w[1]) + (m2 * w[2] + m3 * w[3]); }
         }
-        u32x4 w; w.x = pg8::cvt_pk_bf16(acc[0], acc[1]); w.y = pg8::cvt_pk_bf16(acc[2], acc[3]); w.z = pg8::cvt_pk_bf16(acc[4], acc[5]); w.w = pg8::cvt_pk_bf16(acc[6], acc[7]);
-        *(u32x4*)(dst + (size_t)j * 1024 + kb * 64 + k8) = w;
+#pragma unroll
+        for (int jj = 0; jj < 4; ++jj) { u32x2 w; w.x = pg8::cvt_pk_bf16(acc[0][jj], acc[1][jj]); w.y = pg8::cvt_pk_bf16(acc[2][jj], acc[3][jj]);
+            *(u32x2*)(dst + (size_t)(j4 + jj) * 1024 + kb * 128 + k4) = w; }
         __syncthreads();
     }
 }
@@ -481,17 +500,18 @@
     for (int k = 0; k < 6; ++k) { const int id = tid + 512 * k, row = id >> 6, c = id & 63, s = s0 - 8 + row;
         v[k] = (s >= 0 && s < SEQ) ? *(const u32x4*)(Q + ((size_t)(b * SEQ + s)) * 512 + c * 8) : (u32x4){0u, 0u, 0u, 0u}; }
 }
-__device__ __forceinline__ void pool_phase(const Params& p, LAS unsigned char* lds, int G) {
-    const bf16_t* Q = (const bf16_t*)(p.ws + OFF_Q); bf16_t* YC = (bf16_t*)(p.ws + OFF_YCAT);
+__device__ __forceinline__ int pool_tile_of(int tt) { return (tt & 7) * 128 + (tt >> 3); }
+__device__ __forceinline__ void pool_phase(const bf16_t* Q, bf16_t* YC, LAS unsigned char* lds, int G, int c) {
     const int tid = tid_opaque(), lane = tid & 63, wid = tid >> 6;
     const int ntiles = NTOK / 32;
     u32x4 v[6];
-    if ((int)blockIdx.x < ntiles) pool_load(v, Q, blockIdx.x, tid);
-    for (int ti = blockIdx.x; ti < ntiles; ti += G) {
+    if (c < ntiles) pool_load(v, Q, pool_tile_of(c), tid);
+    for (int tt = c; tt < ntiles; tt += G) {
+        const int ti = pool_tile_of(tt);
 #pragma unroll
         for (int k = 0; k < 6; ++k) *(LAS u32x4*)(lds + (size_t)(tid + 512 * k) * 16) = v[k];
         __syncthreads();
-        if (ti + G < ntiles) pool_load(v, Q, ti + G, tid);
+        if (tt + G < ntiles) pool_load(v, Q, pool_tile_of(tt + G), tid);
         const int b = ti >> 6, s0 = (ti & 63) * 32, tl = wid * 4 + (lane >> 4), c16 = lane & 15, s = s0 + tl;
         bf16_t* orow = YC + ((size_t)(b * SEQ + s)) * 1024 + 512;
         pool_group<1>(lds, tl, s, 0, c16, orow); pool_group<2>(lds, tl, s, 1, c16, orow); pool_group<4>(lds, tl, s, 2, c16, orow); pool_group<8>(lds, tl, s, 3, c16, orow);
@@ -531,6 +551,13 @@
     }
     nloc = mine > 0u ? mine : 1u; nx = cnt > 0u ? cnt : 1u;
 }
+__device__ __forceinline__ unsigned xcd_census_uniform(unsigned* bar) {
+    if (gridDim.x != 256u) return 0u;
+    unsigned ok = 1u;
+#pragma unroll
+    for (unsigned j = 0; j < 16; ++j) { const unsigned c = xb_ld(&bar[XB_XCNT(j)]); ok &= (j < 8u) ? (c == 32u) : (c == 0u); }
+    return ok;
+}
 __device__ __forceinline__ void xcd_barrier(const XcdBarrier& b) {
     asm volatile("s_waitcnt vmcnt(0)" ::: "memory");
     __syncthreads();
@@ -538,7 +565,7 @@
         unsigned* bar = b.bar;
         __builtin_amdgcn_s_waitcnt(0);
         unsigned nloc = b.st[0], nx = b.st[1];
-        if (nloc == 0u) { xcd_barrier_complete(bar, b.x, nloc, nx); b.st[0] = nloc; b.st[1] = nx; }
+        if (nloc == 0u) { xcd_barrier_complete(bar, b.x, nloc, nx); b.st[0] = nloc; b.st[1] = nx; b.st[3] = xcd_census_uniform(bar); }
         const unsigned old = xb_add(&bar[XB_XSUB(b.x)], 1u);
         const unsigned gen = old / nloc;
         if (old + 1u == (gen + 1u) * nloc) {
@@ -560,6 +587,24 @@
     __syncthreads();
 }
 
+#define XB_LSUB(j)  (3520 + 64 * (j))
+#define XB_LGEN(j)  (4544 + 64 * (j))
+__device__ __forceinline__ void xcd_local_barrier(const XcdBarrier& b) {
+    asm volatile("s_waitcnt vmcnt(0)" ::: "memory");
+    __syncthreads();
+    if (threadIdx.x == 0) {
+        unsigned* bar = b.bar;
+        __builtin_amdgcn_s_waitcnt(0);
+        const unsigned old = xb_add(&bar[XB_LSUB(b.x)], 1u);
+        const unsigned gen = old / 32u;
+        if (old + 1u == (gen + 1u) * 32u) xb_add(&bar[XB_LGEN(b.x)], 1u);
+        else XB_SPIN(xb_ld(&bar[XB_LGEN(b.x)]) == gen, bar);
+        __builtin_amdgcn_fence(__ATOMIC_ACQUIRE, "agent");
+        asm volatile("s_waitcnt vmcnt(0)" ::: "memory");
+    }
+    __syncthreads();
+}
+
 constexpr int NPHASES = 2 + NL * 10;
 __global__ void __launch_bounds__(NTHREADS, 2) fwd_kernel(Params p) {
     extern __shared__ __attribute__((aligned(16))) unsigned char lds_raw[];
@@ -567,23 +612,35 @@
     cg::grid_group grid = cg::this_grid();
     const int G = gridDim.x;
     volatile LAS unsigned* bst = (volatile LAS unsigned*)(lds + LDS_STAGE);
-    if (threadIdx.x == 0) { bst[0] = 0u; bst[1] = 0u; }
+    if (threadIdx.x == 0) { bst[0] = 0u; bst[1] = 0u; bst[2] = 0u; bst[3] = 0u; }
     __syncthreads();
-    XcdBarrier xbar = xcd_barrier_post((unsigned*)(p.ws + OFF_BAR), bst);
+    XcdBarrier xbar; xbar.bar = (unsigned*)(p.ws + OFF_BAR); xbar.x = xb_xcc_id(); xbar.st = bst;
+    if (threadIdx.x == 0) bst[2] = xb_add(&xbar.bar[XB_XCNT(xbar.x)], 1u);
+    int vc = (int)blockIdx.x; bool local = false;
     bf16_t* WGU = (bf16_t*)(p.ws + OFF_WGU); bf16_t* WD = (bf16_t*)(p.ws + OFF_WD); bf16_t* WA = (bf16_t*)(p.ws + OFF_WA); bf16_t* WB = (bf16_t*)(p.ws + OFF_WB);
     bf16_t* WO = (bf16_t*)(p.ws + OFF_WO); bf16_t* TM = (bf16_t*)(p.ws + OFF_TM); bf16_t* H = (bf16_t*)(p.ws + OFF_H); bf16_t* Y = (bf16_t*)(p.ws + OFF_Y);
     bf16_t* HID = (bf16_t*)(p.ws + OFF_HID); bf16_t* PT = (bf16_t*)(p.ws + OFF_PT); bf16_t* Q = (bf16_t*)(p.ws + OFF_Q); bf16_t* YC = (bf16_t*)(p.ws + OFF_YCAT);
     bf16_t* HF = (bf16_t*)(p.ws + OFF_HF); float* NYQ = (float*)(p.ws + OFF_NYQ);
 
     for (int ph = p.ph_lo; ph < p.ph_hi; ++ph) {
-        if (ph > p.ph_lo) { if (ph == p.ph_lo + 1) grid.sync(); else xcd_barrier(xbar); }
+        if (ph > p.ph_lo) {
+            if (p.ph_hi < 0) grid.sync();
+            else if (local && ph > 2) xcd_local_barrier(xbar);
+            else xcd_barrier(xbar);
+            if (XCD_LOCAL && ph == 2 && p.ph_lo == 0) { local = (__builtin_amdgcn_readfirstlane((int)bst[3]) != 0);
+                if (local) { vc = __builtin_amdgcn_readfirstlane((int)bst[2]) * 8 + (int)xbar.x;
+                    unsigned char* slice = p.ws + OFF_HID + (size_t)xbar.x * ((size_t)4096 * FF * 2);
+                    PT = (bf16_t*)(slice - (size_t)xbar.x * ((size_t)4 << 20));
+                    Q = (bf16_t*)(slice + ((size_t)4 << 20) - (size_t)xbar.x * ((size_t)4 << 20));
+                    YC = (bf16_t*)(slice + ((size_t)8 << 20) - (size_t)xbar.x * ((size_t)8 << 20)); HF = YC; } }
+        }
         if (ph == 0) {
             for (int rep = 0; rep < PREP_REPS; ++rep) {
             transpose_phase(p, lds, G);
             tm_phase(p, G);
             mcs_phase(p, lds, G);
             }
-            norm_phase(nullptr, p.in[0], p.out, H, nullptr, nullptr, p.in[1], 0.f, G);
+            norm_phase(nullptr, p.in[0], p.out, H, nullptr, nullptr, p.in[1], 0.f, G, (int)blockIdx.x);
             continue;
         }
         if (ph == 1) { for (int rep = 0; rep < FOLD_REPS; ++rep) fold_phase(p, lds, G); continue; }
@@ -591,27 +648,27 @@
         if (s == 0 || s == 7) {
             const int f = (s == 7);
             pg8::Gemm g{H, WGU + (size_t)(l * 2 + f) * 5632 * 1024, NTOK, 5632, 1024};
-            pg8::Order S; S.init(NTOK, 5632, G, (int)blockIdx.x, 0);
+            pg8::Order S; S.init(NTOK, 5632, G, vc, 0, G1_WGM);
             pg8::EpiSwiGLU E{HID, 0};
             for (int rep = 0; rep < GEMM_REPS; ++rep) { E.dry = (rep > 0 && p.ph_lo >= 0); pg8::gemm_phase<pg8::EpiSwiGLU, pg8::Order, true, true>(lds, g, S, E); }
         } else if (s == 2 || s == 6 || s == 9) {
             const float* gpost = (s == 2 ? p.in[5] : s == 6 ? p.in[12] : p.in[17]) + (size_t)l * DM;
             const float* gpre = (s == 2 ? p.in[6] + (size_t)l * DM : s == 6 ? p.in[13] + (size_t)l * DM : p.in[1] + (size_t)(l + 1) * DM);
             const bool fin = (s == 9 && l == NL - 1);
-            norm_phase(Y, p.out, p.out, fin ? nullptr : H, s == 2 ? HF : nullptr, gpost, gpre, s == 6 ? 1.0f : 0.5f, G);
+            norm_phase(Y, p.out, p.out, fin ? nullptr : H, s == 2 ? HF : nullptr, gpost, gpre, s == 6 ? 1.0f : 0.5f, G, vc);
         } else {
             const int nsub = (s == 3) ? 2 : 1;
-            if (s == 3) nyq_phase(WA + (size_t)l * 1024 * 1024, H, NYQ, G);
+            if (s == 3) nyq_phase(WA + (size_t)l * 1024 * 1024, H, NYQ, G, vc);
             for (int sub = 0; sub < nsub; ++sub) {
                 pg8::Gemm g; pg8::Order S; pg8::EpiMap E;
-                if (s == 1 || s == 8) { const int f = (s == 8); g = pg8::Gemm{HID, WD + (size_t)(l * 2 + f) * 1024 * 2816, NTOK, 1024, 2816}; S.init(NTOK, 1024, G, (int)blockIdx.x, 0); E = pg8::EpiMap{Y, 1024, 0, 0, nullptr}; }
-                else if (s == 3 && sub == 0) { g = pg8::Gemm{WA + (size_t)l * 1024 * 1024, HF, 1024, NTOK, 1024}; S.init(1024, NTOK, G, (int)blockIdx.x, 2); E = pg8::EpiMap{PT, 2048, 1, 0, nullptr}; }
-                else if (s == 3) { g = pg8::Gemm{H, WB + (size_t)l * 512 * 1024, NTOK, 512, 1024}; S.init(NTOK, 512, G, (int)blockIdx.x, 0); E = pg8::EpiMap{Q, 512, 0, 0, nullptr}; }
-                else if (s == 4) { g = pg8::Gemm{TM, PT, 2048, 8192, 2048}; S.init(2048, 8192, G, (int)blockIdx.x, 1); E = pg8::EpiMap{YC, 1024, 2, 0, NYQ}; }
-                else { g = pg8::Gemm{YC, WO + (size_t)l * 1024 * 1024, NTOK, 1024, 1024}; S.init(NTOK, 1024, G, (int)blockIdx.x, 0); E = pg8::EpiMap{Y, 1024, 0, 0, nullptr}; }
+                if (s == 1 || s == 8) { const int f = (s == 8); g = pg8::Gemm{HID, WD + (size_t)(l * 2 + f) * 1024 * 2816, NTOK, 1024, 2816}; S.init(NTOK, 1024, G, vc, 0); E = pg8::EpiMap{Y, 1024, 0, 0, nullptr}; }
+                else if (s == 3 && sub == 0) { g = pg8::Gemm{WA + (size_t)l * 1024 * 1024, HF, 1024, NTOK, 1024}; S.init(1024, NTOK, G, vc, 2); E = pg8::EpiMap{PT, 2048, 1, 0, nullptr}; }
+                else if (s == 3) { g = pg8::Gemm{H, WB + (size_t)l * 512 * 1024, NTOK, 512, 1024}; S.init(NTOK, 512, G, vc, 0); E = pg8::EpiMap{Q, 512, 0, 0, nullptr}; }
+                else if (s == 4) { g = pg8::Gemm{TM, PT, 2048, 8192, 2048}; S.init(2048, 8192, G, vc, 1); E = pg8::EpiMap{YC, 1024, 2, 0, NYQ}; }
+                else { g = pg8::Gemm{YC, WO + (size_t)l * 1024 * 1024, NTOK, 1024, 1024}; S.init(NTOK, 1024, G, vc, 0); E = pg8::EpiMap{Y, 1024, 0, 0, nullptr}; }
                 for (int rep = 0; rep < GEMM_REPS; ++rep) { E.dry = (rep > 0 && p.ph_lo >= 0); pg8::gemm_phase<pg8::EpiMap, pg8::Order, true, true>(lds, g, S, E); }
             }
-            if (s == 4) for (int rep = 0; rep < POOL_REPS; ++rep) pool_phase(p, lds, G);
+            if (s == 4) for (int rep = 0; rep < POOL_REPS; ++rep) pool_phase(Q, YC, lds, G, vc);
         }
     }
 }
```

Result: faster. 5.732 ms (-4.7%).
